# Kernel optimization log

Hardware: AMD Instinct MI355X
Metric: run time of the kernel (lower is better)

Reference implementation:

```python
"""One inference step of a 2-layer YOCO-style hybrid decoder trunk (mLSTM layer, then a
dilated sliding-window attention layer reading K/V produced once from the mLSTM output stream),
run for a prompt group and a sample group that share the same weights.

Inputs
  x_prompt      (BATCH, SEQ, D_MODEL)        new sequences, positions 0..SEQ-1
  x_sample      (DEC_BATCH, DEC_SEQ, D_MODEL) new tokens at positions PAST_LEN..PAST_LEN+DEC_SEQ-1
  state_mlstm_C (N_A_LAYERS, DEC_BATCH, MLSTM_HEADS, MLSTM_HEAD_DIM, MLSTM_HEAD_DIM) stabilised matrix memory
  state_mlstm_n (N_A_LAYERS, DEC_BATCH, MLSTM_HEADS, MLSTM_HEAD_DIM)                 stabilised normaliser
  state_mlstm_m (N_A_LAYERS, DEC_BATCH, MLSTM_HEADS)                                 running-max stabiliser
  cache_kv_w128 / cache_kv_w512 / cache_kv_w2048
                (DEC_BATCH, min(W, PAST_LEN), 2, GROUP_HEADS, ATTN_HEAD_DIM)
                last rows of the shared (QK-normed) keys [.,.,0] and values [.,.,1] of each head group
  weights (see setup_inputs)

Returns the tuple
  (y_prompt (BATCH, SEQ, D_MODEL), y_sample (DEC_BATCH, DEC_SEQ, D_MODEL),
   C_prompt (N_A_LAYERS, BATCH, H, Dh, Dh), n_prompt (N_A_LAYERS, BATCH, H, Dh), m_prompt (N_A_LAYERS, BATCH, H),
   C_sample (N_A_LAYERS, DEC_BATCH, H, Dh, Dh), n_sample (N_A_LAYERS, DEC_BATCH, H, Dh), m_sample (N_A_LAYERS, DEC_BATCH, H),
   kv128_prompt (BATCH, min(128, SEQ), 2, GH, HD), kv512_prompt (BATCH, min(512, SEQ), 2, GH, HD),
   kv2048_prompt (BATCH, min(2048, SEQ), 2, GH, HD),
   kv128_sample, kv512_sample, kv2048_sample (DEC_BATCH, DEC_SEQ, 2, GH, HD)  new rows to append to the window buffers)
"""
import math
import jax, jax.numpy as jnp
from jax import lax

D_MODEL = 1024
BATCH = 8
SEQ = 4096
DEPTH = 2
DEC_BATCH = 32
DEC_SEQ = 8
PAST_LEN = 16384

N_A_LAYERS = DEPTH // 2
N_B_LAYERS = DEPTH - N_A_LAYERS
MLSTM_HEADS = 4
MLSTM_INNER = 2 * D_MODEL
MLSTM_HEAD_DIM = MLSTM_INNER // MLSTM_HEADS
MLSTM_CHUNK = 64
GROUPS = ((128, 1), (512, 4), (2048, 16))
N_GROUPS = len(GROUPS)
GROUP_HEADS = 8
ATTN_HEAD_DIM = 64
N_Q_HEADS = N_GROUPS * GROUP_HEADS
ATTN_OUT = GROUP_HEADS * ATTN_HEAD_DIM
ATTN_BLOCK = 128
N_BUCKETS = 32
MAX_DISTANCE = 2048
EPS = 1e-6


def _rmsnorm(x, g):
    xf = x.astype(jnp.float32)
    y = xf * lax.rsqrt(jnp.mean(xf * xf, axis=-1, keepdims=True) + EPS)
    return (y * g.astype(jnp.float32)).astype(x.dtype)


def _t5_bucket(dist):
    exact = N_BUCKETS // 2
    d = jnp.maximum(dist, 1).astype(jnp.float32)
    large = exact + (jnp.log(d / exact) / math.log(MAX_DISTANCE / exact) * (N_BUCKETS - exact)).astype(jnp.int32)
    return jnp.where(dist < exact, dist, jnp.minimum(large, N_BUCKETS - 1))


def _mlstm_scan(q, k, v, ig, lf, C0, n0, m0):
    '''Chunkwise-parallel mLSTM, exactly equal to the per-token recurrence with running-max stabiliser.
    q, k, v: (B, T, H, Dh) f32; ig (log input gate), lf (log forget gate): (B, T, H) f32;
    C0 (B, H, Dh, Dh) stored as [key, value]; n0 (B, H, Dh); m0 (B, H).'''
    B, T, H, Dh = q.shape
    L = min(MLSTM_CHUNK, T)
    pad = (-T) % L
    if pad:
        q = jnp.pad(q, ((0, 0), (0, pad), (0, 0), (0, 0)))
        k = jnp.pad(k, ((0, 0), (0, pad), (0, 0), (0, 0)))
        v = jnp.pad(v, ((0, 0), (0, pad), (0, 0), (0, 0)))
        ig = jnp.pad(ig, ((0, 0), (0, pad), (0, 0)), constant_values=-jnp.inf)
        lf = jnp.pad(lf, ((0, 0), (0, pad), (0, 0)))
    nc = (T + pad) // L

    def chunks(a):
        a = a.reshape((B, nc, L) + a.shape[2:])
        return jnp.moveaxis(a, (1, 2), (0, 3))

    causal = jnp.tril(jnp.ones((L, L), dtype=bool))

    def step(carry, xs):
        C, n, m = carry
        qc, kc, vc, igc, lfc = xs
        b = jnp.cumsum(lfc, axis=-1)
        log_inter = b + m[..., None]
        log_d = jnp.where(causal, b[..., :, None] - b[..., None, :] + igc[..., None, :], -jnp.inf)
        m_t = jnp.maximum(log_inter, jnp.max(log_d, axis=-1))
        dmat = jnp.exp(log_d - m_t[..., None])
        inter = jnp.exp(log_inter - m_t)
        s = jnp.einsum('bhtd,bhsd->bhts', qc, kc) * dmat
        num = jnp.einsum('bhts,bhse->bhte', s, vc) + inter[..., None] * jnp.einsum('bhtd,bhde->bhte', qc, C)
        den = jnp.sum(s, axis=-1) + inter * jnp.einsum('bhtd,bhd->bht', qc, n)
        h = num / jnp.maximum(jnp.abs(den), jnp.exp(-m_t))[..., None]
        m_new = m_t[..., -1]
        w_in = jnp.exp(b[..., -1:] - b + igc - m_new[..., None])
        decay = jnp.exp(b[..., -1] + m - m_new)
        C_new = decay[..., None, None] * C + jnp.einsum('bhsd,bhse->bhde', kc * w_in[..., None], vc)
        n_new = decay[..., None] * n + jnp.einsum('bhsd,bhs->bhd', kc, w_in)
        return (C_new, n_new, m_new), h

    (C, n, m), hs = lax.scan(step, (C0, n0, m0), (chunks(q), chunks(k), chunks(v), chunks(ig), chunks(lf)))
    hs = jnp.moveaxis(hs, (0, 3), (1, 2)).reshape(B, nc * L, H, Dh)[:, :T]
    return hs, (C, n, m)


def _mlstm_layer(x, C0, n0, m0, norm_g, w_in, b_gates, h_gain, w_out):
    f32 = jnp.float32
    B, T, _ = x.shape
    H, Dh, DI = MLSTM_HEADS, MLSTM_HEAD_DIM, MLSTM_INNER
    p = _rmsnorm(x, norm_g) @ w_in
    q, k, v, o, z = (p[..., i * DI:(i + 1) * DI] for i in range(5))
    gates = p[..., 5 * DI:].astype(f32) + b_gates.astype(f32)
    ig = gates[..., :H]
    lf = jax.nn.log_sigmoid(gates[..., H:])
    heads = lambda a: a.astype(f32).reshape(B, T, H, Dh)
    h, (C, n, m) = _mlstm_scan(heads(q), heads(k) * (Dh ** -0.5), heads(v), ig, lf,
                               C0.astype(f32), n0.astype(f32), m0.astype(f32))
    h = h * lax.rsqrt(jnp.mean(h * h, axis=-1, keepdims=True) + EPS)
    h = h.reshape(B, T, DI) * h_gain.astype(f32)
    y = (h * jax.nn.sigmoid(o.astype(f32)) * jax.nn.silu(z.astype(f32))).astype(x.dtype) @ w_out
    return x + y, C, n, m


def _shared_kv(x, norm_g, w_kv, k_gain):
    B, T, _ = x.shape
    p = _rmsnorm(x, norm_g) @ w_kv
    k = _rmsnorm(p[..., :N_Q_HEADS * ATTN_HEAD_DIM].reshape(B, T, N_Q_HEADS, ATTN_HEAD_DIM), k_gain)
    v = p[..., N_Q_HEADS * ATTN_HEAD_DIM:].reshape(B, T, N_Q_HEADS, ATTN_HEAD_DIM)
    return k, v


def _b_query(x, norm_g, w_in, q_gain):
    B, T, _ = x.shape
    p = _rmsnorm(x, norm_g) @ w_in
    q = _rmsnorm(p[..., :N_Q_HEADS * ATTN_HEAD_DIM].reshape(B, T, N_Q_HEADS, ATTN_HEAD_DIM), q_gain)
    z = p[..., N_Q_HEADS * ATTN_HEAD_DIM:]
    return q, z


def _group_prompt(q, k, v, bias_tab, win, dil):
    '''Causal dilated window attention over a full sequence: keys at distances 0, dil, ..., win.
    Positions are split into residue classes mod dil; each class is a plain causal window of
    win//dil keys, evaluated in banded 128-query blocks against (previous, current) key blocks.'''
    B, T, GH, HD = q.shape
    J = win // dil
    span = dil * ATTN_BLOCK
    Tp = -(-T // span) * span
    pad = Tp - T
    S = Tp // dil
    nb = S // ATTN_BLOCK
    padt = lambda a: jnp.pad(a, ((0, 0), (0, pad), (0, 0), (0, 0)))

    def blocks(a):
        a = a.reshape(B, S, dil, GH, HD).transpose(0, 2, 1, 3, 4)
        return a.reshape(B * dil, nb, ATTN_BLOCK, GH, HD)

    def with_prev(a):
        prev = jnp.concatenate([jnp.zeros_like(a[:, :1]), a[:, :-1]], axis=1)
        return jnp.concatenate([prev, a], axis=2)

    qb = blocks(padt(q))
    kc = with_prev(blocks(padt(k)))
    vc = with_prev(blocks(padt(v)))
    qi = jnp.arange(ATTN_BLOCK)[:, None]
    kj = jnp.arange(2 * ATTN_BLOCK)[None, :]
    rel = qi + ATTN_BLOCK - kj
    band = (rel >= 0) & (rel <= J)
    valid = band[None] & ((jnp.arange(nb) > 0)[:, None, None] | (kj >= ATTN_BLOCK)[None])
    bias = bias_tab.astype(jnp.float32)[_t5_bucket(jnp.clip(rel, 0, J) * dil)]
    s = jnp.einsum('bnqhd,bnkhd->bnhqk', qb, kc).astype(jnp.float32) * (HD ** -0.5)
    s = s + jnp.moveaxis(bias, -1, 0)[None, None]
    s = jnp.where(valid[None, :, None], s, -jnp.inf)
    lse = jax.nn.logsumexp(s, axis=-1)
    p = jnp.exp(s - lse[..., None])
    o = jnp.einsum('bnhqk,bnkhd->bnqhd', p.astype(vc.dtype), vc)
    o = o.reshape(B, dil, S, GH, HD).transpose(0, 2, 1, 3, 4).reshape(B, Tp, GH, HD)[:, :T]
    lse = jnp.moveaxis(lse, 2, 3).reshape(B, dil, S, GH).transpose(0, 2, 1, 3).reshape(B, Tp, GH)[:, :T]
    return o, lse


def _group_sample(q, k_new, v_new, buf, bias_tab, win, dil):
    '''New tokens attend to strided keys gathered from (window buffer ++ new rows).'''
    B, S, GH, HD = q.shape
    L = buf.shape[1]
    J = win // dil
    k_all = jnp.concatenate([buf[:, :, 0].astype(k_new.dtype), k_new], axis=1)
    v_all = jnp.concatenate([buf[:, :, 1].astype(v_new.dtype), v_new], axis=1)
    j = jnp.arange(J + 1)
    idx = L + jnp.arange(S)[:, None] - dil * j[None, :]
    valid = idx >= 0
    idx = jnp.maximum(idx, 0)
    kg = k_all[:, idx]
    vg = v_all[:, idx]
    bias = bias_tab.astype(jnp.float32)[_t5_bucket(dil * j)]
    s = jnp.einsum('bshd,bsjhd->bshj', q, kg).astype(jnp.float32) * (HD ** -0.5) + bias.T[None, None]
    s = jnp.where(valid[None, :, None, :], s, -jnp.inf)
    lse = jax.nn.logsumexp(s, axis=-1)
    p = jnp.exp(s - lse[..., None])
    o = jnp.einsum('bshj,bsjhd->bshd', p.astype(vg.dtype), vg)
    return o, lse


def _merge(x, outs, lses, z, w_out):
    B, T, _ = x.shape
    w = jax.nn.softmax(jnp.stack(lses, axis=0), axis=0)
    o = jnp.sum(w[..., None] * jnp.stack(outs, axis=0).astype(jnp.float32), axis=0)
    y = (o.reshape(B, T, ATTN_OUT) * jax.nn.silu(z.astype(jnp.float32))).astype(x.dtype) @ w_out
    return x + y


def _dilated_layer_prompt(x, k, v, norm_g, w_in, q_gain, rel_bias, w_out):
    q, z = _b_query(x, norm_g, w_in, q_gain)
    outs, lses = [], []
    for g, (win, dil) in enumerate(GROUPS):
        sl = slice(g * GROUP_HEADS, (g + 1) * GROUP_HEADS)
        o, lse = _group_prompt(q[:, :, sl], k[:, :, sl], v[:, :, sl], rel_bias[:, sl], win, dil)
        outs.append(o)
        lses.append(lse)
    return _merge(x, outs, lses, z, w_out)


def _dilated_layer_sample(x, k, v, bufs, norm_g, w_in, q_gain, rel_bias, w_out):
    q, z = _b_query(x, norm_g, w_in, q_gain)
    outs, lses = [], []
    for g, (win, dil) in enumerate(GROUPS):
        sl = slice(g * GROUP_HEADS, (g + 1) * GROUP_HEADS)
        o, lse = _group_sample(q[:, :, sl], k[:, :, sl], v[:, :, sl], bufs[g], rel_bias[:, sl], win, dil)
        outs.append(o)
        lses.append(lse)
    return _merge(x, outs, lses, z, w_out)


def _window_rows(k, v, g):
    win = GROUPS[g][0]
    sl = slice(g * GROUP_HEADS, (g + 1) * GROUP_HEADS)
    rows = min(win, k.shape[1])
    return jnp.stack([k[:, -rows:, sl], v[:, -rows:, sl]], axis=2)


def _new_rows(k, v, g):
    sl = slice(g * GROUP_HEADS, (g + 1) * GROUP_HEADS)
    return jnp.stack([k[:, :, sl], v[:, :, sl]], axis=2)


def setup_inputs(seed: int = 0) -> dict:
    key = jax.random.key(seed)
    ks = jax.random.split(key, 24)
    f32 = jnp.float32
    nrm = lambda kk, shape, scale=1.0: scale * jax.random.normal(kk, shape, f32)
    H, Dh, DI = MLSTM_HEADS, MLSTM_HEAD_DIM, MLSTM_INNER
    QW = N_Q_HEADS * ATTN_HEAD_DIM
    wl = [min(w, PAST_LEN) for w, _ in GROUPS]
    b_gates = jnp.concatenate([nrm(ks[11], (N_A_LAYERS, H), 0.1),
                               jnp.linspace(3.0, 6.0, H)[None, :] + nrm(ks[12], (N_A_LAYERS, H), 0.1)], axis=-1)
    return {
        'x_prompt': nrm(ks[0], (BATCH, SEQ, D_MODEL)),
        'x_sample': nrm(ks[1], (DEC_BATCH, DEC_SEQ, D_MODEL)),
        'state_mlstm_C': nrm(ks[2], (N_A_LAYERS, DEC_BATCH, H, Dh, Dh), Dh ** -0.5),
        'state_mlstm_n': nrm(ks[3], (N_A_LAYERS, DEC_BATCH, H, Dh), Dh ** -0.5),
        'state_mlstm_m': nrm(ks[4], (N_A_LAYERS, DEC_BATCH, H)),
        'cache_kv_w128': nrm(ks[5], (DEC_BATCH, wl[0], 2, GROUP_HEADS, ATTN_HEAD_DIM)),
        'cache_kv_w512': nrm(ks[6], (DEC_BATCH, wl[1], 2, GROUP_HEADS, ATTN_HEAD_DIM)),
        'cache_kv_w2048': nrm(ks[7], (DEC_BATCH, wl[2], 2, GROUP_HEADS, ATTN_HEAD_DIM)),
        'norm_a': 1.0 + nrm(ks[8], (N_A_LAYERS, D_MODEL), 0.02),
        'w_in_a': nrm(ks[9], (N_A_LAYERS, D_MODEL, 5 * DI + 2 * H), D_MODEL ** -0.5),
        'b_gates_a': b_gates,
        'hnorm_a': 1.0 + nrm(ks[10], (N_A_LAYERS, DI), 0.02),
        'w_out_a': nrm(ks[13], (N_A_LAYERS, DI, D_MODEL), DI ** -0.5),
        'norm_kv': 1.0 + nrm(ks[14], (D_MODEL,), 0.02),
        'w_kv': nrm(ks[15], (D_MODEL, 2 * QW), D_MODEL ** -0.5),
        'k_norm': 1.0 + nrm(ks[16], (ATTN_HEAD_DIM,), 0.02),
        'norm_b': 1.0 + nrm(ks[17], (N_B_LAYERS, D_MODEL), 0.02),
        'w_in_b': nrm(ks[18], (N_B_LAYERS, D_MODEL, QW + ATTN_OUT), D_MODEL ** -0.5),
        'q_norm': 1.0 + nrm(ks[19], (N_B_LAYERS, ATTN_HEAD_DIM), 0.02),
        'rel_bias': nrm(ks[20], (N_BUCKETS, N_Q_HEADS), 0.5),
        'w_out_b': nrm(ks[21], (N_B_LAYERS, ATTN_OUT, D_MODEL), ATTN_OUT ** -0.5),
    }


def reference(x_prompt, x_sample, state_mlstm_C, state_mlstm_n, state_mlstm_m,
              cache_kv_w128, cache_kv_w512, cache_kv_w2048,
              norm_a, w_in_a, b_gates_a, hnorm_a, w_out_a,
              norm_kv, w_kv, k_norm,
              norm_b, w_in_b, q_norm, rel_bias, w_out_b):
    f32 = jnp.float32
    bufs = (cache_kv_w128, cache_kv_w512, cache_kv_w2048)
    n_p = x_prompt.shape[0]
    xp, xs = x_prompt, x_sample
    Cp, Np, Mp, Cs, Ns, Ms = [], [], [], [], [], []
    kp = vp = ks = vs = None
    for layer in range(DEPTH):
        if layer < N_A_LAYERS:
            a = (norm_a[layer], w_in_a[layer], b_gates_a[layer], hnorm_a[layer], w_out_a[layer])
            zero_C = jnp.zeros((n_p, MLSTM_HEADS, MLSTM_HEAD_DIM, MLSTM_HEAD_DIM), f32)
            zero_n = jnp.zeros((n_p, MLSTM_HEADS, MLSTM_HEAD_DIM), f32)
            zero_m = jnp.zeros((n_p, MLSTM_HEADS), f32)
            xp, c, n, m = _mlstm_layer(xp, zero_C, zero_n, zero_m, *a)
            Cp.append(c)
            Np.append(n)
            Mp.append(m)
            xs, c, n, m = _mlstm_layer(xs, state_mlstm_C[layer], state_mlstm_n[layer], state_mlstm_m[layer], *a)
            Cs.append(c)
            Ns.append(n)
            Ms.append(m)
            if layer == N_A_LAYERS - 1:
                kp, vp = _shared_kv(xp, norm_kv, w_kv, k_norm)
                ks, vs = _shared_kv(xs, norm_kv, w_kv, k_norm)
        else:
            i = layer - N_A_LAYERS
            b = (norm_b[i], w_in_b[i], q_norm[i], rel_bias, w_out_b[i])
            xp = _dilated_layer_prompt(xp, kp, vp, *b)
            xs = _dilated_layer_sample(xs, ks, vs, bufs, *b)
    kv128_p, kv512_p, kv2048_p = [_window_rows(kp, vp, g) for g in range(N_GROUPS)]
    kv128_s, kv512_s, kv2048_s = [_new_rows(ks, vs, g) for g in range(N_GROUPS)]
    return (xp, xs, jnp.stack(Cp), jnp.stack(Np), jnp.stack(Mp), jnp.stack(Cs), jnp.stack(Ns), jnp.stack(Ms),
            kv128_p, kv512_p, kv2048_p, kv128_s, kv512_s, kv2048_s)
```

## Files before the change

kernel.hip:

```cpp
#include <hip/hip_runtime.h>
#include <hip/hip_cooperative_groups.h>
#include <cstdio>
#include <cstdint>
namespace cg = cooperative_groups;

#define GAS __attribute__((address_space(1)))
#define LAS __attribute__((address_space(3)))
#define DI __device__ __forceinline__
typedef unsigned short bf16;
typedef short bf16x8 __attribute__((ext_vector_type(8)));
typedef short s16x4 __attribute__((ext_vector_type(4)));
typedef float f32x4 __attribute__((ext_vector_type(4)));
typedef float f32x2 __attribute__((ext_vector_type(2)));
typedef float f32x16 __attribute__((ext_vector_type(16)));
typedef unsigned v4u __attribute__((ext_vector_type(4)));
typedef unsigned v2u __attribute__((ext_vector_type(2)));
#define LDS_WAIT() asm volatile("s_waitcnt lgkmcnt(0)" ::: "memory")
#define VM_WAIT() asm volatile("s_waitcnt vmcnt(0)" ::: "memory")
#define MFMA32(a, b, c) __builtin_amdgcn_mfma_f32_32x32x16_bf16((a), (b), (c), 0, 0, 0)
#define MFMA16(a, b, c) __builtin_amdgcn_mfma_f32_16x16x32_bf16((a), (b), (c), 0, 0, 0)

typedef __bf16 bf16x2_t __attribute__((ext_vector_type(2)));
DI unsigned pk2(float lo, float hi) { return __builtin_bit_cast(unsigned, __builtin_convertvector((f32x2){lo, hi}, bf16x2_t)); }
DI unsigned f2bf(float f) { return pk2(f, 0.f) & 0xffffu; }
DI float bf_lo(unsigned u) { return __builtin_bit_cast(float, u << 16); }
DI float bf_hi(unsigned u) { return __builtin_bit_cast(float, u & 0xffff0000u); }
DI float xsum16(float s) { float a = s, b = s; asm("s_nop 1\n\tv_permlane16_swap_b32 %0, %1" : "+v"(a), "+v"(b)); return a + b; }
DI float xsum32(float s) { float a = s, b = s; asm("s_nop 1\n\tv_permlane32_swap_b32 %0, %1" : "+v"(a), "+v"(b)); return a + b; }
DI float xmax16(float s) { float a = s, b = s; asm("s_nop 1\n\tv_permlane16_swap_b32 %0, %1" : "+v"(a), "+v"(b)); return fmaxf(a, b); }
DI float xmax32(float s) { float a = s, b = s; asm("s_nop 1\n\tv_permlane32_swap_b32 %0, %1" : "+v"(a), "+v"(b)); return fmaxf(a, b); }
DI float wave_sum(float v) {
#pragma unroll
    for (int o = 1; o < 16; o <<= 1) v += __shfl_xor(v, o);
    return xsum32(xsum16(v));
}
DI int lane_id() { int l; asm volatile("v_mbcnt_lo_u32_b32 %0, -1, 0\n\tv_mbcnt_hi_u32_b32 %0, -1, %0" : "=v"(l)); return l; }
DI float fsigmoid(float x) { return __builtin_amdgcn_rcpf(1.0f + __builtin_amdgcn_exp2f(-1.4426950408889634f * x)); }
DI float fgate(float o, float z) { return z * __builtin_amdgcn_rcpf((1.0f + __builtin_amdgcn_exp2f(-1.4426950408889634f * o)) * (1.0f + __builtin_amdgcn_exp2f(-1.4426950408889634f * z))); }

constexpr int D = 1024, BATCH = 8, SEQ = 4096, DECB = 32, DECS = 8;
constexpr int TP = BATCH * SEQ, TS = DECB * DECS, M = TP + TS;
constexpr int NH = 4, DI_ = 2048, DH = 512;
constexpr int NP1 = 5 * DI_;
constexpr int WIN_LD = NP1 + 2 * NH;
constexpr int QW = 1536, N2 = 2 * QW + QW + 512;
constexpr int HD = 64, GH = 8, NQH = 24, AOUT = 512;
constexpr float EPS = 1e-6f;

constexpr size_t O_Y = 0;
constexpr size_t O_CP = (size_t)M * D;
constexpr size_t O_NP = O_CP + (size_t)BATCH * NH * DH * DH;
constexpr size_t O_MP = O_NP + (size_t)BATCH * NH * DH;
constexpr size_t O_CS = O_MP + BATCH * NH;
constexpr size_t O_NS = O_CS + (size_t)DECB * NH * DH * DH;
constexpr size_t O_MS = O_NS + (size_t)DECB * NH * DH;
constexpr size_t O_KV128P = O_MS + DECB * NH;
constexpr size_t O_KV512P = O_KV128P + (size_t)BATCH * 128 * 1024;
constexpr size_t O_KV2048P = O_KV512P + (size_t)BATCH * 512 * 1024;
constexpr size_t O_KV128S = O_KV2048P + (size_t)BATCH * 2048 * 1024;
constexpr size_t O_KV512S = O_KV128S + (size_t)TS * 1024;
constexpr size_t O_KV2048S = O_KV512S + (size_t)TS * 1024;
constexpr size_t O_END = O_KV2048S + (size_t)TS * 1024;

constexpr size_t MiB = 1u << 20;
constexpr size_t WS_CTL = 0;
constexpr size_t WS_WA = 1 * MiB;
constexpr size_t WS_WOA = 21 * MiB;
constexpr size_t WS_W2 = 25 * MiB;
constexpr size_t WS_WOB = 35 * MiB;
constexpr size_t WS_XN = 36 * MiB;
constexpr size_t WS_GATES = 101 * MiB;
constexpr size_t WS_RNORM = 103 * MiB;
constexpr size_t WS_HSS = 966 * MiB;
constexpr size_t WS_SS1 = 124 * MiB;
constexpr size_t WS_A3 = 127 * MiB;
constexpr size_t WS_P1 = 256 * MiB;
constexpr size_t WS_KVQZ = 256 * MiB;
constexpr size_t WS_OG = 579 * MiB;
constexpr size_t WS_LSE = 676 * MiB;
constexpr size_t WS_A5 = 680 * MiB;
constexpr size_t WS_SCALG = 901 * MiB;
constexpr size_t WS_NEED = 984 * MiB;

constexpr size_t P1_V = (size_t)TP * 4096, P1_PART = (size_t)TP * 2048, P1_S = P1_V + 3 * P1_PART;
constexpr int LDS_BYTES = 163840;
constexpr int NTHR = 512;

struct Params { const float* in[21]; float* out; unsigned char* ws; };


typedef GAS unsigned gu32;
#define XB_TMO      128
#define XB_XCNT(j)  (256  + 64 * (j))
#define XB_XSUB(j)  (1280 + 64 * (j))
#define XB_XGEN(j)  (2304 + 64 * (j))
#define XB_TOP      3328
#define XB_TOPGEN   3392
#define XCD_BAR_WORDS 3456
#define XB_SPIN_CAP (1u << 18)

__device__ __forceinline__ unsigned xb_ld(unsigned* p)              { return __hip_atomic_load(p, __ATOMIC_RELAXED, __HIP_MEMORY_SCOPE_AGENT); }
__device__ __forceinline__ unsigned xb_add(unsigned* p, unsigned v) { return __hip_atomic_fetch_add(p, v, __ATOMIC_RELAXED, __HIP_MEMORY_SCOPE_AGENT); }
__device__ __forceinline__ unsigned xb_xcc_id() { return (unsigned)__builtin_amdgcn_s_getreg((3 << 11) | 20) & 0xFu; }
#define XB_SPIN(cond, bar) do { unsigned _sp = 0; while (cond) { __builtin_amdgcn_s_sleep(1); \
    if ((++_sp & 255u) == 0u) { if (xb_ld(&(bar)[XB_TMO])) break; if (_sp > XB_SPIN_CAP) { atomicAdd(&(bar)[XB_TMO], 1u); break; } } } } while (0)

struct XcdBarrier {
    unsigned* bar; unsigned x;
    volatile LAS unsigned* st;
};

__device__ __forceinline__ XcdBarrier xcd_barrier_post(unsigned* bar, volatile LAS unsigned* st) {
    XcdBarrier b; b.bar = bar; b.x = xb_xcc_id(); b.st = st;
    if (threadIdx.x == 0) (void)xb_add(&bar[XB_XCNT(b.x)], 1u);
    return b;
}
__device__ __forceinline__ void xcd_barrier_complete(unsigned* bar, unsigned x, unsigned& nloc, unsigned& nx) {
    const unsigned G = gridDim.x * gridDim.y * gridDim.z;
    unsigned sum, cnt, mine, sp = 0u;
    for (;;) {
        sum = 0u; cnt = 0u; mine = 0u;
#pragma unroll
        for (unsigned j = 0; j < 16; ++j) { const unsigned c = xb_ld(&bar[XB_XCNT(j)]); sum += c; cnt += (c > 0u) ? 1u : 0u; mine = (j == x) ? c : mine; }
        if (sum == G) break;
        __builtin_amdgcn_s_sleep(1);
        if ((++sp & 255u) == 0u) { if (xb_ld(&bar[XB_TMO])) break; if (sp > XB_SPIN_CAP) { atomicAdd(&bar[XB_TMO], 1u); break; } }
    }
    nloc = mine > 0u ? mine : 1u; nx = cnt > 0u ? cnt : 1u;
}

__device__ __forceinline__ void xcd_barrier(const XcdBarrier& b) {
    asm volatile("s_waitcnt vmcnt(0)" ::: "memory");
    __syncthreads();
    if (threadIdx.x == 0) {
        unsigned* bar = b.bar;
        __builtin_amdgcn_s_waitcnt(0);
        unsigned nloc = b.st[0], nx = b.st[1];
        if (nloc == 0u) { xcd_barrier_complete(bar, b.x, nloc, nx); b.st[0] = nloc; b.st[1] = nx; }
        const unsigned old = xb_add(&bar[XB_XSUB(b.x)], 1u);
        const unsigned gen = old / nloc;
        if (old + 1u == (gen + 1u) * nloc) {
            __builtin_amdgcn_fence(__ATOMIC_RELEASE, "agent");
            asm volatile("s_waitcnt vmcnt(0)" ::: "memory");
            const unsigned og = xb_add(&bar[XB_TOP], 1u);
            const unsigned tg = og / nx;
            if (og + 1u == (tg + 1u) * nx) xb_add(&bar[XB_TOPGEN], 1u);
            else XB_SPIN(xb_ld(&bar[XB_TOPGEN]) == tg, bar);
            __builtin_amdgcn_fence(__ATOMIC_ACQUIRE, "agent");
            xb_add(&bar[XB_XGEN(b.x)], 1u);
            asm volatile("s_waitcnt vmcnt(0)" ::: "memory");
        } else {
            XB_SPIN(xb_ld(&bar[XB_XGEN(b.x)]) == gen, bar);
            __builtin_amdgcn_fence(__ATOMIC_ACQUIRE, "agent");
            asm volatile("s_waitcnt vmcnt(0)" ::: "memory");
        }
    }
    __syncthreads();
}

namespace pg8 {
constexpr int BM = 256, BK = 64, HALF = 128, HTB = HALF * BK * 2, STAGE_BYTES = 8 * HTB, NXCD = 8, WGM = 8;
constexpr int XTAB = STAGE_BYTES;
__host__ __device__ __forceinline__ int lds_byte(int r, int c) { const int st = (r >> 4) * 2 + (c >> 5), rr = r & 15, cc = c & 31, ob = rr * 64 + cc * 2; return st * 1024 + (ob ^ (((ob >> 9) & 1) << 5)); }
__host__ __device__ __forceinline__ void stage_rc(int b, int& R, int& C) { const int st = b / 1024, sb = b % 1024, swz = sb ^ (((sb >> 9) & 1) << 5); R = (st >> 1) * 16 + swz / 64; C = (st & 1) * 32 + (swz % 64) / 2; }
__host__ __device__ __forceinline__ int perm32(int rho) { const int n = rho >> 4, i = rho & 15; return 8 * (i >> 2) + 4 * n + (i & 3); }

struct Unit { int pm, pn; };
struct Gemm { const bf16* A; const bf16* Bt; int M, N, K; };
struct StaticOrder {
    int nM, nN, nwg, G, c;
    __device__ void init(int M_, int N_, int G_, int c_) { nM = M_ / BM; nN = N_ / BM; nwg = nM * nN; G = G_; c = c_; }
    __device__ bool next(int i, Unit& u) const {
        const long L = (long)i * G + c; if (L >= nwg) return false;
        int wgid = (int)L; { const int q = nwg / NXCD, r = nwg % NXCD, xcd = wgid % NXCD, off = wgid / NXCD; wgid = (xcd < r ? xcd * (q + 1) : r * (q + 1) + (xcd - r) * q) + off; }
        const int nig = WGM * nN, gid = wgid / nig, fm = gid * WGM, gsz = (nM - fm) < WGM ? (nM - fm) : WGM;
        u.pm = fm + ((wgid % nig) % gsz); u.pn = (wgid % nig) / gsz; return true;
    }
};
DI unsigned cvt_pk_bf16(float lo, float hi) { return pk2(lo, hi); }

template <class Epi, bool ALIGN_EPI, bool SP2>
DI void gemm_phase(LAS unsigned char* lds, const Gemm g, const StaticOrder& S, const Epi& E, int wv) {
    int tid_ = (wv << 6) | lane_id(); asm volatile("" : "+v"(tid_)); const int tid = tid_, wid = __builtin_amdgcn_readfirstlane(tid >> 6), lane = tid & 63, wr = wid >> 2, wc = wid & 3, fr = lane & 15, fq = lane >> 4;
    const int K = g.K, nt = K / BK;
    unsigned voffA[2], voffB[2];
#pragma unroll
    for (int i = 0; i < 2; ++i) { int R, C; stage_rc(tid * 16 + i * 8192, R, C); const int Rb = Epi::PERM ? ((R & ~31) + perm32(R & 31)) : R;
        voffA[i] = (unsigned)(R * K + C) * 2u; voffB[i] = (unsigned)(Rb * K + C) * 2u; }
    const size_t kstep = (size_t)(BK * 2);
    const size_t hstep = (size_t)HALF * K * 2;
    const size_t tstep = 2 * hstep;
    const unsigned ldsw = (unsigned)wid * 1024u;
    const int aoff = lds_byte(wr * 64 + fr, fq * 8), boff = lds_byte(wc * 32 + fr, fq * 8);
#define PG8_SA(b, h) (((b) * 2 + (h)) * HTB)
#define PG8_SB(b, h) ((4 + (b) * 2 + (h)) * HTB)
#define PG8_STAGE(bufoff, gbase, voff) do { _Pragma("unroll") for (int _i = 0; _i < 2; ++_i) \
        __builtin_amdgcn_global_load_lds((const unsigned*)((const char*)(gbase) + (voff)[_i]), (LAS unsigned*)(lds + (bufoff) + ldsw + _i * 8192), 16, 0, 0); } while (0)
#define PG8_LDA(dst, b, h) do { _Pragma("unroll") for (int m = 0; m < 4; ++m) _Pragma("unroll") for (int k = 0; k < 2; ++k) dst[m][k] = *(const LAS bf16x8*)(lds + PG8_SA(b, h) + aoff + m * 2048 + k * 1024); } while (0)
#define PG8_LDB(dst, b, h) do { _Pragma("unroll") for (int n = 0; n < 2; ++n) _Pragma("unroll") for (int k = 0; k < 2; ++k) dst[n][k] = *(const LAS bf16x8*)(lds + PG8_SB(b, h) + boff + n * 2048 + k * 1024); } while (0)
#define PG8_MMA(ai, bj, At, Bt) do { __builtin_amdgcn_s_setprio(1); _Pragma("unroll") for (int m = 0; m < 4; ++m) _Pragma("unroll") for (int n = 0; n < 2; ++n) _Pragma("unroll") for (int k = 0; k < 2; ++k) \
        acc[ai][bj][m][n] = __builtin_amdgcn_mfma_f32_16x16x32_bf16(Bt[n][k], At[m][k], acc[ai][bj][m][n], 0, 0, 0); __builtin_amdgcn_s_setprio(0); } while (0)
#define PG8_WAIT_V(n) asm volatile("s_waitcnt vmcnt(" #n ")" ::: "memory")
#define PG8_WAIT_L(n) asm volatile("s_waitcnt lgkmcnt(" #n ")" ::: "memory")
#define PG8_BAR __builtin_amdgcn_s_barrier()
#define PG8_SCHED __builtin_amdgcn_sched_barrier(0)
    Unit cur, nxt; int ui = 0;
    if (!S.next(0, cur)) return;
    f32x4 acc[2][2][4][2];
#pragma unroll
    for (int a = 0; a < 2; ++a)
#pragma unroll
        for (int b = 0; b < 2; ++b)
#pragma unroll
            for (int m = 0; m < 4; ++m)
#pragma unroll
                for (int n = 0; n < 2; ++n) acc[a][b][m][n] = (f32x4){0.f, 0.f, 0.f, 0.f};
    bf16x8 At[4][2], B0[2][2], B1[2][2];
    const char* cA = (const char*)g.A + (size_t)cur.pm * tstep; const char* cB = (const char*)g.Bt + (size_t)cur.pn * tstep;
    if constexpr (Epi::HAS_PREP) E.prep(cur, 0, lds, tid);
    if constexpr (SP2) {
        PG8_STAGE(PG8_SB(0, 0), cB, voffB); PG8_STAGE(PG8_SB(0, 1), cB + hstep, voffB); PG8_STAGE(PG8_SA(0, 0), cA, voffA); PG8_STAGE(PG8_SA(0, 1), cA + hstep, voffA);
        if (wr == 1) PG8_BAR;
        PG8_WAIT_V(2); PG8_BAR;
        PG8_STAGE(PG8_SB(1, 0), cB + kstep, voffB); PG8_STAGE(PG8_SA(1, 0), cA + kstep, voffA); PG8_STAGE(PG8_SB(1, 1), cB + hstep + kstep, voffB);
        PG8_WAIT_V(6); PG8_BAR;
    } else {
        PG8_STAGE(PG8_SB(0, 0), cB, voffB); PG8_STAGE(PG8_SA(0, 0), cA, voffA); PG8_STAGE(PG8_SB(0, 1), cB + hstep, voffB); PG8_STAGE(PG8_SA(0, 1), cA + hstep, voffA);
        if (wr == 1) PG8_BAR;
        PG8_WAIT_V(4); PG8_BAR;
        PG8_STAGE(PG8_SB(1, 0), cB + kstep, voffB); PG8_STAGE(PG8_SA(1, 0), cA + kstep, voffA); PG8_STAGE(PG8_SB(1, 1), cB + hstep + kstep, voffB);
        PG8_WAIT_V(6); PG8_BAR;
    }
    for (;;) {
        const bool has_next = S.next(ui + 1, nxt);
        const char* nA = has_next ? (const char*)g.A + (size_t)nxt.pm * tstep : cA; const char* nB = has_next ? (const char*)g.Bt + (size_t)nxt.pn * tstep : cB;
        for (int t = 0; t < nt; t += 2) {
            const bool last = (t == nt - 2);
            const char* a1 = cA + (size_t)(t + 1) * kstep;
            const char* a2 = last ? nA : cA + (size_t)(t + 2) * kstep; const char* b2 = last ? nB : cB + (size_t)(t + 2) * kstep;
            const char* a3 = a2 + kstep; const char* b3 = b2 + kstep;
            if constexpr (Epi::HAS_PREP) { if (last && has_next) E.prep(nxt, ui + 1, lds, tid); }
            if constexpr (SP2) {
            PG8_LDB(B0, 0, 0); PG8_LDB(B1, 0, 1); PG8_SCHED; PG8_LDA(At, 0, 0); PG8_STAGE(PG8_SA(1, 1), a1 + hstep, voffA);
            PG8_WAIT_V(8); PG8_WAIT_L(0); PG8_BAR; PG8_MMA(0, 0, At, B0); PG8_MMA(0, 1, At, B1); PG8_BAR; PG8_SCHED;
            PG8_LDA(At, 0, 1); PG8_STAGE(PG8_SB(0, 0), b2, voffB); PG8_STAGE(PG8_SB(0, 1), b2 + hstep, voffB); PG8_STAGE(PG8_SA(0, 0), a2, voffA);
            PG8_WAIT_V(8); PG8_WAIT_L(0); PG8_BAR; PG8_MMA(1, 0, At, B0); PG8_MMA(1, 1, At, B1); PG8_BAR; PG8_SCHED;
            PG8_LDB(B0, 1, 0); PG8_LDB(B1, 1, 1); PG8_SCHED; PG8_LDA(At, 1, 0); PG8_STAGE(PG8_SA(0, 1), a2 + hstep, voffA);
            PG8_WAIT_V(8); PG8_WAIT_L(0); PG8_BAR; PG8_MMA(0, 0, At, B0); PG8_MMA(0, 1, At, B1); PG8_BAR; PG8_SCHED;
            PG8_LDA(At, 1, 1); PG8_STAGE(PG8_SB(1, 0), b3, voffB); PG8_STAGE(PG8_SB(1, 1), b3 + hstep, voffB); PG8_STAGE(PG8_SA(1, 0), a3, voffA);
            PG8_WAIT_V(8); PG8_WAIT_L(0); PG8_BAR; PG8_MMA(1, 0, At, B0); PG8_MMA(1, 1, At, B1); PG8_BAR; PG8_SCHED;
            } else {
            PG8_LDB(B0, 0, 0); PG8_SCHED; PG8_LDA(At, 0, 0); PG8_STAGE(PG8_SA(1, 1), a1 + hstep, voffA);
            PG8_WAIT_L(8); PG8_BAR; PG8_WAIT_L(0); PG8_MMA(0, 0, At, B0); PG8_BAR; PG8_SCHED;
            PG8_LDB(B1, 0, 1); PG8_STAGE(PG8_SB(0, 0), b2, voffB);
            PG8_BAR; PG8_WAIT_L(0); PG8_MMA(0, 1, At, B1); PG8_BAR;
            PG8_LDA(At, 0, 1); PG8_STAGE(PG8_SA(0, 0), a2, voffA);
            PG8_BAR; PG8_WAIT_L(0); PG8_MMA(1, 0, At, B0); PG8_BAR; PG8_SCHED;
            PG8_STAGE(PG8_SB(0, 1), b2 + hstep, voffB);
            PG8_WAIT_V(6); PG8_BAR; PG8_MMA(1, 1, At, B1); PG8_BAR;
            PG8_LDB(B0, 1, 0); PG8_SCHED; PG8_LDA(At, 1, 0); PG8_STAGE(PG8_SA(0, 1), a2 + hstep, voffA);
            PG8_WAIT_L(8); PG8_BAR; PG8_WAIT_L(0); PG8_MMA(0, 0, At, B0); PG8_BAR; PG8_SCHED;
            PG8_LDB(B1, 1, 1); PG8_STAGE(PG8_SB(1, 0), b3, voffB);
            PG8_BAR; PG8_WAIT_L(0); PG8_MMA(0, 1, At, B1); PG8_BAR;
            PG8_LDA(At, 1, 1); PG8_STAGE(PG8_SA(1, 0), a3, voffA);
            PG8_BAR; PG8_WAIT_L(0); PG8_MMA(1, 0, At, B0); PG8_BAR; PG8_SCHED;
            PG8_STAGE(PG8_SB(1, 1), b3 + hstep, voffB);
            PG8_WAIT_V(6); PG8_BAR; PG8_MMA(1, 1, At, B1); PG8_BAR;
            }
            if constexpr (Epi::RESCALE) { if ((((t + 2) & 7) == 0) && !last) E.rescale(acc, ((t + 2) >> 3) - 1, ui, lds, wr, fr); }
        }
        if constexpr (ALIGN_EPI) { if (wr == 0) PG8_BAR; }
        E(acc, cur, ui, lds, wr, wc, fr, fq);
        if (!has_next) break;
#pragma unroll
        for (int a = 0; a < 2; ++a)
#pragma unroll
            for (int b = 0; b < 2; ++b)
#pragma unroll
                for (int m = 0; m < 4; ++m)
#pragma unroll
                    for (int n = 0; n < 2; ++n) acc[a][b][m][n] = (f32x4){0.f, 0.f, 0.f, 0.f};
        cur = nxt; cA = nA; cB = nB; ++ui;
        if constexpr (ALIGN_EPI) { if (wr == 1) PG8_BAR; }
    }
    PG8_WAIT_V(0);
    if constexpr (!ALIGN_EPI) { if (wr == 0) PG8_BAR; }
    PG8_BAR;
#undef PG8_SA
#undef PG8_SB
#undef PG8_STAGE
#undef PG8_LDA
#undef PG8_LDB
#undef PG8_MMA
#undef PG8_WAIT_V
#undef PG8_WAIT_L
#undef PG8_BAR
#undef PG8_SCHED
}


constexpr int XSCR = XTAB + 8192;
DI void wave_xpose(LAS unsigned char* scr, int fr, int c0, int c1, v4u p0, v4u p1, int lane, v4u& o0, v4u& o1) {
    *(LAS v4u*)(scr + fr * 128 + ((c0 ^ (fr & 7)) << 4)) = p0;
    *(LAS v4u*)(scr + fr * 128 + ((c1 ^ (fr & 7)) << 4)) = p1;
    asm volatile("s_waitcnt lgkmcnt(0)" ::: "memory");
    const int r = lane >> 3, c = lane & 7;
    o0 = *(const LAS v4u*)(scr + r * 128 + ((c ^ (r & 7)) << 4));
    o1 = *(const LAS v4u*)(scr + (r + 8) * 128 + ((c ^ (r & 7)) << 4));
    asm volatile("s_waitcnt lgkmcnt(0)" ::: "memory");
}
struct EpiP1 {
    static constexpr bool PERM = true, HAS_PREP = false, RESCALE = false;
    bf16* O; int ldc;
    DI void prep(const Unit&, int, LAS unsigned char*, int) const {}
    DI void rescale(f32x4 (&)[2][2][4][2], int, int, LAS unsigned char*, int, int) const {}
    DI void operator()(const f32x4 (&acc)[2][2][4][2], const Unit& u, int, LAS unsigned char* lds, int wr, int wc, int fr, int fq) const {
        const int lane = fr + 16 * fq, wid = wr * 4 + wc;
        LAS unsigned char* scr = lds + XSCR + wid * 2048;
        const int rr = lane >> 3, cc = lane & 7;
        const int col = u.pn * BM + 64 * wc + 8 * cc;
        const int part = col >> 11, hh = (col >> 9) & 3, d = col & 511;
#pragma unroll
        for (int ai = 0; ai < 2; ++ai)
#pragma unroll
            for (int m = 0; m < 4; ++m) { const f32x4 a0 = acc[ai][0][m][0], a1 = acc[ai][0][m][1], b0 = acc[ai][1][m][0], b1 = acc[ai][1][m][1];
                v4u p0, p1; p0.x = cvt_pk_bf16(a0[0], a0[1]); p0.y = cvt_pk_bf16(a0[2], a0[3]); p0.z = cvt_pk_bf16(a1[0], a1[1]); p0.w = cvt_pk_bf16(a1[2], a1[3]);
                p1.x = cvt_pk_bf16(b0[0], b0[1]); p1.y = cvt_pk_bf16(b0[2], b0[3]); p1.z = cvt_pk_bf16(b1[0], b1[1]); p1.w = cvt_pk_bf16(b1[2], b1[3]);
                v4u o[2]; wave_xpose(scr, fr, fq, 4 + fq, p0, p1, lane, o[0], o[1]);
#pragma unroll
                for (int h = 0; h < 2; ++h) { const int row = u.pm * BM + ai * HALF + wr * 64 + m * 16 + rr + 8 * h; size_t off;
                    if (row >= TP) off = P1_S + (size_t)(row - TP) * NP1 + col;
                    else { const int b = row >> 12, c = (row >> 6) & 63, t = row & 63;
                        if (part < 2) off = ((((size_t)(4 * c + (d >> 7)) * 32 + (b * 4 + hh)) * 2) + part) * 8192 + t * 128 + (d & 127);
                        else off = P1_V + (size_t)(part - 2) * P1_PART + (((size_t)c * 32 + (b * 4 + hh)) * 8 + (d >> 6)) * 4096 + t * 64 + (d & 63); }
                    *(v4u*)(O + off) = o[h]; } }
    }
};

struct EpiG3 {
    static constexpr bool PERM = false, HAS_PREP = true, RESCALE = true;
    const float* hss;
    const bf16* xn; const float* rnorm;
    float* out;
    bf16* xb;
    float* ss1;
    DI void prep(const Unit& u, int ui, LAS unsigned char* lds, int tid) const {
        LAS float* T = (LAS float*)(lds + XTAB + (ui & 1) * 4096);
        if (tid < 256) {
            const float* p = hss + (size_t)(u.pm * BM + tid) * 32; float f[4];
#pragma unroll
            for (int h = 0; h < 4; ++h) { float s = 0.f;
#pragma unroll
                for (int j = 0; j < 2; ++j) { const f32x4 v = *(const f32x4*)(p + h * 8 + j * 4); s += (v[0] + v[1]) + (v[2] + v[3]); }
                f[h] = __builtin_amdgcn_rsqf(s * (1.0f / 512.0f) + EPS); }
            *(LAS f32x4*)(T + tid * 4) = (f32x4){f[0] / f[1], f[1] / f[2], f[2] / f[3], f[3]};
        }
        asm volatile("s_waitcnt vmcnt(0) lgkmcnt(0)" ::: "memory"); __builtin_amdgcn_s_barrier(); asm volatile("" ::: "memory");
    }
    DI void rescale(f32x4 (&acc)[2][2][4][2], int seg, int ui, LAS unsigned char* lds, int wr, int fr) const {
        const LAS float* T = (const LAS float*)(lds + XTAB + (ui & 1) * 4096);
#pragma unroll
        for (int ai = 0; ai < 2; ++ai)
#pragma unroll
            for (int m = 0; m < 4; ++m) { const float r = T[(ai * HALF + wr * 64 + m * 16 + fr) * 4 + seg];
#pragma unroll
                for (int bj = 0; bj < 2; ++bj)
#pragma unroll
                    for (int n = 0; n < 2; ++n) acc[ai][bj][m][n] = acc[ai][bj][m][n] * r; }
    }
    DI void operator()(const f32x4 (&acc)[2][2][4][2], const Unit& u, int ui, LAS unsigned char* lds, int wr, int wc, int fr, int fq) const {
        const LAS float* T = (const LAS float*)(lds + XTAB + (ui & 1) * 4096);
        const int lane = fr + 16 * fq, wid = wr * 4 + wc;
        LAS unsigned char* scr = lds + XSCR + wid * 2048;
        const int rr = lane >> 3, cc = lane & 7;
        v2u xv[2][2][2]; float rn[2][2];
        auto xoff = [&](int ai, int m, int bj, int h) -> size_t { return (size_t)(u.pm * BM + ai * HALF + wr * 64 + m * 16 + rr + 8 * h) * D + u.pn * BM + bj * HALF + wc * 32 + 4 * cc; };
#pragma unroll
        for (int h = 0; h < 2; ++h) { rn[0][h] = rnorm[u.pm * BM + wr * 64 + rr + 8 * h];
#pragma unroll
            for (int bj = 0; bj < 2; ++bj) xv[0][bj][h] = *(const v2u*)(xn + xoff(0, 0, bj, h)); }
#pragma unroll
        for (int gi = 0; gi < 8; ++gi) { const int ai = gi >> 2, m = gi & 3;
            if (gi < 7) {
#pragma unroll
                for (int h = 0; h < 2; ++h) { rn[(gi + 1) & 1][h] = rnorm[u.pm * BM + ((gi + 1) >> 2) * HALF + wr * 64 + ((gi + 1) & 3) * 16 + rr + 8 * h];
#pragma unroll
                    for (int bj = 0; bj < 2; ++bj) xv[(gi + 1) & 1][bj][h] = *(const v2u*)(xn + xoff((gi + 1) >> 2, (gi + 1) & 3, bj, h)); } }
            const float r = T[(ai * HALF + wr * 64 + m * 16 + fr) * 4 + 3];
            float ssq[2] = {0.f, 0.f};
#pragma unroll
            for (int bj = 0; bj < 2; ++bj) { v4u o0, o1;
                wave_xpose(scr, fr, fq, 4 + fq, __builtin_bit_cast(v4u, acc[ai][bj][m][0] * r), __builtin_bit_cast(v4u, acc[ai][bj][m][1] * r), lane, o0, o1);
#pragma unroll
                for (int h = 0; h < 2; ++h) { const int row = u.pm * BM + ai * HALF + wr * 64 + m * 16 + rr + 8 * h; const int c = u.pn * BM + bj * HALF + wc * 32 + 4 * cc;
                    const v2u xq = xv[gi & 1][bj][h]; const float rnh = rn[gi & 1][h];
                    const f32x4 o = (f32x4){bf_lo(xq.x), bf_hi(xq.x), bf_lo(xq.y), bf_hi(xq.y)} * rnh + __builtin_bit_cast(f32x4, h ? o1 : o0);
                    ssq[h] += (o[0] * o[0] + o[1] * o[1]) + (o[2] * o[2] + o[3] * o[3]);
                    v2u w; w.x = cvt_pk_bf16(o[0], o[1]); w.y = cvt_pk_bf16(o[2], o[3]); *(v2u*)(xb + (size_t)row * D + c) = w; } }
#pragma unroll
            for (int h = 0; h < 2; ++h) { float s = ssq[h]; s += __shfl_xor(s, 1); s += __shfl_xor(s, 2); s += __shfl_xor(s, 4);
                if (cc == 0) ss1[(size_t)(u.pm * BM + ai * HALF + wr * 64 + m * 16 + rr + 8 * h) * 16 + u.pn * 4 + wc] = s; }
        }
    }
};

struct EpiG4 {
    static constexpr bool PERM = true, HAS_PREP = true, RESCALE = false;
    const float* ss1;
    const float* kgain; const float* qgain;
    bf16* O;
    float* out;
    DI void prep(const Unit& u, int ui, LAS unsigned char* lds, int tid) const {
        LAS float* T = (LAS float*)(lds + XTAB + (ui & 1) * 4096);
        if (tid < 256) { const float* p = ss1 + (size_t)(u.pm * BM + tid) * 16; float s = 0.f;
#pragma unroll
            for (int j = 0; j < 4; ++j) { const f32x4 v = *(const f32x4*)(p + j * 4); s += (v[0] + v[1]) + (v[2] + v[3]); }
            T[tid] = __builtin_amdgcn_rsqf(s * (1.0f / 1024.0f) + EPS); }
        asm volatile("s_waitcnt vmcnt(0) lgkmcnt(0)" ::: "memory"); __builtin_amdgcn_s_barrier(); asm volatile("" ::: "memory");
    }
    DI void rescale(f32x4 (&)[2][2][4][2], int, int, LAS unsigned char*, int, int) const {}
    DI void operator()(const f32x4 (&acc)[2][2][4][2], const Unit& u, int ui, LAS unsigned char* lds, int wr, int wc, int fr, int fq) const {
        const LAS float* T = (const LAS float*)(lds + XTAB + (ui & 1) * 4096);
        const int pn = u.pn; const int kind = pn < 6 ? 0 : (pn < 12 ? 1 : (pn < 18 ? 2 : 3));
        const bool normed = (kind == 0 || kind == 2);
        const float* gp = (kind == 0) ? kgain : qgain;
        f32x4 gv[2][2];
#pragma unroll
        for (int bj = 0; bj < 2; ++bj)
#pragma unroll
            for (int n = 0; n < 2; ++n) gv[bj][n] = normed ? *(const f32x4*)(gp + 32 * bj + 8 * fq + 4 * n) : (f32x4){1.f, 1.f, 1.f, 1.f};
        const int lcol = pn * BM + 64 * wc + 8 * fq;
        const int head = (kind < 2) ? ((pn - 6 * kind) * 4 + wc) : 0;
        const int grp = head >> 3, hs = head & 7;
        const int wrows = grp == 0 ? 128 : (grp == 1 ? 512 : 2048);
        const size_t obase_p = grp == 0 ? O_KV128P : (grp == 1 ? O_KV512P : O_KV2048P);
        const size_t obase_s = grp == 0 ? O_KV128S : (grp == 1 ? O_KV512S : O_KV2048S);
#pragma unroll
        for (int ai = 0; ai < 2; ++ai)
#pragma unroll
            for (int m = 0; m < 4; ++m) { const int rl = ai * HALF + wr * 64 + m * 16 + fr; const int row = u.pm * BM + rl; const float rs = T[rl];
                f32x4 x[2][2]; float ssq = 0.f;
#pragma unroll
                for (int bj = 0; bj < 2; ++bj)
#pragma unroll
                    for (int n = 0; n < 2; ++n) { x[bj][n] = acc[ai][bj][m][n] * rs; ssq += (x[bj][n][0] * x[bj][n][0] + x[bj][n][1] * x[bj][n][1]) + (x[bj][n][2] * x[bj][n][2] + x[bj][n][3] * x[bj][n][3]); }
                if (normed) { ssq = xsum32(xsum16(ssq)); const float hr = __builtin_amdgcn_rsqf(ssq * (1.0f / 64.0f) + EPS);
#pragma unroll
                    for (int bj = 0; bj < 2; ++bj)
#pragma unroll
                        for (int n = 0; n < 2; ++n) x[bj][n] = x[bj][n] * hr * gv[bj][n]; }
                bf16* rowp = O + (size_t)row * N2 + lcol;
#pragma unroll
                for (int bj = 0; bj < 2; ++bj) { v4u w; w.x = cvt_pk_bf16(x[bj][0][0], x[bj][0][1]); w.y = cvt_pk_bf16(x[bj][0][2], x[bj][0][3]); w.z = cvt_pk_bf16(x[bj][1][0], x[bj][1][1]); w.w = cvt_pk_bf16(x[bj][1][2], x[bj][1][3]);
                    *(v4u*)(rowp + 32 * bj) = w; }
                if (kind < 2) {
                    float* dst = nullptr;
                    if (row >= TP) dst = out + obase_s + (size_t)(row - TP) * 1024 + kind * 512 + hs * 64;
                    else { const int b = row >> 12, t = row & 4095; if (t >= SEQ - wrows) dst = out + obase_p + ((size_t)b * wrows + (t - (SEQ - wrows))) * 1024 + kind * 512 + hs * 64; }
                    if (dst) {
#pragma unroll
                        for (int bj = 0; bj < 2; ++bj)
#pragma unroll
                            for (int n = 0; n < 2; ++n) *(f32x4*)(dst + 32 * bj + 8 * fq + 4 * n) = x[bj][n]; }
                }
                asm volatile("" ::: "memory"); }
    }
};

struct EpiG5 {
    static constexpr bool PERM = false, HAS_PREP = false, RESCALE = false;
    float* out; const bf16* xb;
    DI void prep(const Unit&, int, LAS unsigned char*, int) const {}
    DI void rescale(f32x4 (&)[2][2][4][2], int, int, LAS unsigned char*, int, int) const {}
    DI void operator()(const f32x4 (&acc)[2][2][4][2], const Unit& u, int, LAS unsigned char* lds, int wr, int wc, int fr, int fq) const {
        const int lane = fr + 16 * fq, wid = wr * 4 + wc;
        LAS unsigned char* scr = lds + XSCR + wid * 2048;
        const int rr = lane >> 3, cc = lane & 7;
        v2u xv[2][2][2];
        auto xoff = [&](int ai, int m, int bj, int h) -> size_t { return (size_t)(u.pm * BM + ai * HALF + wr * 64 + m * 16 + rr + 8 * h) * D + u.pn * BM + bj * HALF + wc * 32 + 4 * cc; };
#pragma unroll
        for (int bj = 0; bj < 2; ++bj)
#pragma unroll
            for (int h = 0; h < 2; ++h) xv[0][bj][h] = *(const v2u*)(xb + xoff(0, 0, bj, h));
#pragma unroll
        for (int gi = 0; gi < 8; ++gi) { const int ai = gi >> 2, m = gi & 3;
            if (gi < 7) {
#pragma unroll
                for (int bj = 0; bj < 2; ++bj)
#pragma unroll
                    for (int h = 0; h < 2; ++h) xv[(gi + 1) & 1][bj][h] = *(const v2u*)(xb + xoff((gi + 1) >> 2, (gi + 1) & 3, bj, h)); }
#pragma unroll
            for (int bj = 0; bj < 2; ++bj) { v4u o0, o1;
                wave_xpose(scr, fr, fq, 4 + fq, __builtin_bit_cast(v4u, acc[ai][bj][m][0]), __builtin_bit_cast(v4u, acc[ai][bj][m][1]), lane, o0, o1);
#pragma unroll
                for (int h = 0; h < 2; ++h) { const v2u xq = xv[gi & 1][bj][h]; const f32x4 x1 = (f32x4){bf_lo(xq.x), bf_hi(xq.x), bf_lo(xq.y), bf_hi(xq.y)};
                    *(f32x4*)(out + xoff(ai, m, bj, h)) = x1 + __builtin_bit_cast(f32x4, h ? o1 : o0); } }
        }
    }
};
}

DI void p0_tr_item(const float* W, int ldw, int ncol0, int K, const float* gain, float cscale, bf16* WT, int drow0, LAS float* scr, int kb, int lane) {
    const int k0 = 64 * kb;
    f32x4 wv_[8];
#pragma unroll
    for (int i = 0; i < 8; ++i) wv_[i] = *(const f32x4*)(W + (size_t)(k0 + 8 * i + (lane >> 3)) * ldw + ncol0 + 4 * (lane & 7));
#pragma unroll
    for (int i = 0; i < 8; ++i) { const int kk = 8 * i + (lane >> 3); const float gsc = (gain ? gain[k0 + kk] : 1.0f) * cscale; LAS float* d = scr + kk * 33 + 4 * (lane & 7);
        d[0] = wv_[i][0] * gsc; d[1] = wv_[i][1] * gsc; d[2] = wv_[i][2] * gsc; d[3] = wv_[i][3] * gsc; }
    LDS_WAIT(); asm volatile("" ::: "memory");
    const int c = lane & 7;
#pragma unroll
    for (int j = 0; j < 4; ++j) { const int n = (lane >> 3) + 8 * j; const LAS float* s = scr + (8 * c) * 33 + n;
        v4u o; o.x = pk2(s[0 * 33], s[1 * 33]); o.y = pk2(s[2 * 33], s[3 * 33]); o.z = pk2(s[4 * 33], s[5 * 33]); o.w = pk2(s[6 * 33], s[7 * 33]);
        *(v4u*)(WT + (size_t)(drow0 + n) * K + k0 + 8 * c) = o; }
    LDS_WAIT(); asm volatile("" ::: "memory");
}

DI void p0_phase(const Params& P, LAS unsigned char* lds, int vcu, int G, int wv) {
    int tid_ = (wv << 6) | lane_id(); asm volatile("" : "+v"(tid_)); const int tid = tid_, lane = tid & 63, wave = __builtin_amdgcn_readfirstlane(tid >> 6);
    unsigned char* ws = P.ws;
    const float* norm_a = P.in[8]; const float* w_in_a = P.in[9]; const float* b_gates = P.in[10]; const float* hnorm_a = P.in[11]; const float* w_out_a = P.in[12];
    const float* norm_kv = P.in[13]; const float* w_kv = P.in[14]; const float* norm_b = P.in[16]; const float* w_in_b = P.in[17]; const float* w_out_b = P.in[20];
    LAS float* WG = (LAS float*)(lds + 98304);
    for (int i = tid; i < 8 * 1024; i += NTHR) { const int k = i >> 3, g = i & 7; WG[g * 1024 + k] = w_in_a[(size_t)k * WIN_LD + NP1 + g] * norm_a[k]; }
    LAS float* scr = (LAS float*)(lds + wave * 8704);
    const int gw = vcu * 8 + wave, NGW = G * 8;
    constexpr int I_A = 16 * 320, I_OA = 32 * 32, I_2 = 16 * 160, I_OB = 8 * 32, NIT = I_A + I_OA + I_2 + I_OB;
    for (int it = gw; it < NIT; it += NGW) {
        int r = it;
        if (r < I_A) { const int kb = r / 320, nb = r % 320, n0 = 32 * nb; const float cs = (n0 >= 2048 && n0 < 4096) ? 0.04419417382415922f : 1.0f;
            { const int unit = n0 >> 8, l0 = n0 & 255, wc = l0 >> 6, bj = (l0 >> 5) & 1; const int drow = unit * 256 + 128 * bj + 32 * wc;
              p0_tr_item(w_in_a, WIN_LD, n0, 1024, norm_a, cs, (bf16*)(ws + WS_WA), drow, scr, kb, lane); } continue; } r -= I_A;
        if (r < I_OA) { const int kb = r / 32, nb = r % 32; p0_tr_item(w_out_a, 1024, 32 * nb, 2048, hnorm_a, 1.0f, (bf16*)(ws + WS_WOA), 32 * nb, scr, kb, lane); continue; } r -= I_OA;
        if (r < I_2) { const int kb = r / 160, nb = r % 160, n0 = 32 * nb; const int unit = n0 >> 8, l0 = n0 & 255, wc = l0 >> 6, bj = (l0 >> 5) & 1; const int drow = unit * 256 + 128 * bj + 32 * wc;
            if (n0 < 3072) p0_tr_item(w_kv, 3072, n0, 1024, norm_kv, 1.0f, (bf16*)(ws + WS_W2), drow, scr, kb, lane);
            else p0_tr_item(w_in_b, 2048, n0 - 3072, 1024, norm_b, 1.0f, (bf16*)(ws + WS_W2), drow, scr, kb, lane);
            continue; } r -= I_2;
        { const int kb = r / 32, nb = r % 32; p0_tr_item(w_out_b, 1024, 32 * nb, 512, nullptr, 1.0f, (bf16*)(ws + WS_WOB), 32 * nb, scr, kb, lane); }
    }
    __syncthreads();
    bf16* XN = (bf16*)(ws + WS_XN); float* GATES = (float*)(ws + WS_GATES);
    f32x4 nx[2][4];
    auto rowload = [&](int mA, f32x4 (&dst)[2][4]) {
#pragma unroll
        for (int u = 0; u < 2; ++u) { int m = mA + u * NGW; if (m >= M) m = mA;
            const float* xrow = (m < TP) ? (P.in[0] + (size_t)m * D) : (P.in[1] + (size_t)(m - TP) * D);
            const f32x4* xr = (const f32x4*)xrow + lane;
#pragma unroll
            for (int j = 0; j < 4; ++j) dst[u][j] = xr[64 * j]; } };
    if (gw < M) rowload(gw, nx);
    for (int m0 = gw; m0 < M; m0 += 2 * NGW) {
        const int m1 = m0 + NGW; const bool has1 = m1 < M;
        f32x4 v[2][4]; float s[2] = {0.f, 0.f};
#pragma unroll
        for (int u = 0; u < 2; ++u)
#pragma unroll
            for (int j = 0; j < 4; ++j) v[u][j] = nx[u][j];
        if (m0 + 2 * NGW < M) rowload(m0 + 2 * NGW, nx);
#pragma unroll
        for (int u = 0; u < 2; ++u)
#pragma unroll
            for (int j = 0; j < 4; ++j) s[u] += (v[u][j][0] * v[u][j][0] + v[u][j][1] * v[u][j][1]) + (v[u][j][2] * v[u][j][2] + v[u][j][3] * v[u][j][3]);
        float ga[2][8];
#pragma unroll
        for (int g = 0; g < 8; ++g) {
#pragma unroll
            for (int u = 0; u < 2; ++u) ga[u][g] = 0.f;
#pragma unroll
            for (int j = 0; j < 4; ++j) { const f32x4 w = *(const LAS f32x4*)(WG + g * 1024 + 4 * lane + 256 * j);
#pragma unroll
                for (int u = 0; u < 2; ++u) ga[u][g] += (v[u][j][0] * w[0] + v[u][j][1] * w[1]) + (v[u][j][2] * w[2] + v[u][j][3] * w[3]); } }
#pragma unroll
        for (int o = 1; o < 16; o <<= 1) {
#pragma unroll
            for (int u = 0; u < 2; ++u) { s[u] += __shfl_xor(s[u], o);
#pragma unroll
                for (int g = 0; g < 8; ++g) ga[u][g] += __shfl_xor(ga[u][g], o); } }
#pragma unroll
        for (int u = 0; u < 2; ++u) { s[u] = xsum32(xsum16(s[u]));
#pragma unroll
            for (int g = 0; g < 8; ++g) ga[u][g] = xsum32(xsum16(ga[u][g])); }
#pragma unroll
        for (int u = 0; u < 2; ++u) { if (u == 1 && !has1) break; const int m = u ? m1 : m0;
            const float rnm = sqrtf(s[u] * (1.0f / D) + EPS); const float rstd = 1.0f / rnm;
            if (lane == 0) ((float*)(ws + WS_RNORM))[m] = rnm;
            unsigned long long* o8 = (unsigned long long*)(XN + (size_t)m * D) + lane;
#pragma unroll
            for (int j = 0; j < 4; ++j) o8[64 * j] = (unsigned long long)pk2(v[u][j][0] * rstd, v[u][j][1] * rstd) | ((unsigned long long)pk2(v[u][j][2] * rstd, v[u][j][3] * rstd) << 32);
            if (lane < 8) { float val = 0.f;
#pragma unroll
                for (int g = 0; g < 8; ++g) val = (lane == g) ? ga[u][g] : val;
                val = val * rstd + b_gates[lane];
                if (lane >= 4) val = fminf(val, 0.f) - log1pf(__expf(-fabsf(val)));
                GATES[(size_t)m * 8 + lane] = val; } }
    }
}

namespace scan {
#define TR4(r0, r1, r2, r3, base, o0, o1, o2, o3) asm volatile( \
    "ds_read_b64_tr_b16 %0, %4 offset:%5\n\tds_read_b64_tr_b16 %1, %4 offset:%6\n\tds_read_b64_tr_b16 %2, %4 offset:%7\n\tds_read_b64_tr_b16 %3, %4 offset:%8\n\ts_waitcnt lgkmcnt(0)" \
    : "=&v"(r0), "=&v"(r1), "=&v"(r2), "=&v"(r3) : "v"(base), "i"(o0), "i"(o1), "i"(o2), "i"(o3) : "memory")

DI bf16x8 cat8(s16x4 lo, s16x4 hi) { return __builtin_shufflevector(lo, hi, 0, 1, 2, 3, 4, 5, 6, 7); }

}
namespace scan2 {
constexpr int RING = 0;
constexpr int VSB = 98304;
constexpr int PS = 114688;
constexpr int SCAL = 122880;
constexpr int RS = 131072;
constexpr int QN = 131584;
constexpr int NVEC = 131840;
constexpr int NBF = 133888;
constexpr int LEND = 135936;
constexpr int ATILE = 136192;
constexpr int SSQ = 144384;
constexpr int LEND2 = 145408;
constexpr int OT = 145408, ZT = 153600;
constexpr int LEND3 = 161792;
static_assert(LEND3 <= LDS_BYTES - 32 && LEND + 16 <= ATILE, "scan2 LDS map");


#define SC2_STORE_TILE(cprev) do { if (!DRY) { const size_t rb_ = rowb + (size_t)(cprev) * 64; \
        _Pragma("unroll") for (int i_ = 0; i_ < 2; ++i_) { const int t_ = 16 * wave + (lane >> 3) + 8 * i_, k_ = lane & 7; \
            v4u v_ = *(const LAS v4u*)(lds + ATILE + t_ * 128 + ((k_ ^ ((t_ & 15) >> 1)) << 4)); if (t_ & 1) v_ = (v4u){v_.z, v_.w, v_.x, v_.y}; \
            *(v4u*)(A3 + (rb_ + t_) * DI_ + h * 512 + es * 64 + 8 * k_) = v_; } \
        if (lane < 16) { const int t_ = 16 * wave + lane; const LAS float* sq_ = (const LAS float*)(lds + SSQ); \
            HSS[(rb_ + t_) * 32 + h * 8 + es] = (sq_[t_] + sq_[64 + t_]) + (sq_[128 + t_] + sq_[192 + t_]); } } } while (0)
#ifndef SC2_NOPIN
#define SC2_W() do { asm volatile("s_waitcnt lgkmcnt(0)" ::: "memory"); __builtin_amdgcn_sched_barrier(0); } while (0)
#define SC2_SB() __builtin_amdgcn_sched_barrier(0)
#else
#define SC2_W() do {} while (0)
#define SC2_SB() do {} while (0)
#endif
DI int fsw(int r) { return ((r & 3) << 1) | ((r >> 2) & 1) | (r & 8); }
DI bf16x8 cat8(s16x4 lo, s16x4 hi) { return __builtin_shufflevector(lo, hi, 0, 1, 2, 3, 4, 5, 6, 7); }
#define SC2_BAR() do { asm volatile("" ::: "memory"); __builtin_amdgcn_s_barrier(); asm volatile("" ::: "memory"); } while (0)
#define TR2(r0, r1, base, o0, o1) asm volatile("ds_read_b64_tr_b16 %0, %2 offset:%3\n\tds_read_b64_tr_b16 %1, %2 offset:%4\n\ts_waitcnt lgkmcnt(0)" \
    : "=&v"(r0), "=&v"(r1) : "v"(base), "i"(o0), "i"(o1) : "memory")
#define TR8(r0, r1, r2, r3, r4, r5, r6, r7, b0, b1, b2, b3, o0, o1) asm volatile( \
    "ds_read_b64_tr_b16 %0, %8 offset:%12\n\tds_read_b64_tr_b16 %1, %8 offset:%13\n\tds_read_b64_tr_b16 %2, %9 offset:%12\n\tds_read_b64_tr_b16 %3, %9 offset:%13\n\t" \
    "ds_read_b64_tr_b16 %4, %10 offset:%12\n\tds_read_b64_tr_b16 %5, %10 offset:%13\n\tds_read_b64_tr_b16 %6, %11 offset:%12\n\tds_read_b64_tr_b16 %7, %11 offset:%13\n\ts_waitcnt lgkmcnt(0)" \
    : "=&v"(r0), "=&v"(r1), "=&v"(r2), "=&v"(r3), "=&v"(r4), "=&v"(r5), "=&v"(r6), "=&v"(r7) : "v"(b0), "v"(b1), "v"(b2), "v"(b3), "i"(o0), "i"(o1) : "memory")

#define TR8N(r0, r1, r2, r3, r4, r5, r6, r7, b0, b1, b2, b3, o0, o1) asm volatile( \
    "ds_read_b64_tr_b16 %0, %8 offset:%12\n\tds_read_b64_tr_b16 %1, %8 offset:%13\n\tds_read_b64_tr_b16 %2, %9 offset:%12\n\tds_read_b64_tr_b16 %3, %9 offset:%13\n\t" \
    "ds_read_b64_tr_b16 %4, %10 offset:%12\n\tds_read_b64_tr_b16 %5, %10 offset:%13\n\tds_read_b64_tr_b16 %6, %11 offset:%12\n\tds_read_b64_tr_b16 %7, %11 offset:%13" \
    : "=&v"(r0), "=&v"(r1), "=&v"(r2), "=&v"(r3), "=&v"(r4), "=&v"(r5), "=&v"(r6), "=&v"(r7) : "v"(b0), "v"(b1), "v"(b2), "v"(b3), "i"(o0), "i"(o1) : "memory")
#define WAIT8(r0, r1, r2, r3, r4, r5, r6, r7) do { asm volatile("s_waitcnt lgkmcnt(0)" : "+v"(r0), "+v"(r1), "+v"(r2), "+v"(r3), "+v"(r4), "+v"(r5), "+v"(r6), "+v"(r7) :: "memory"); __builtin_amdgcn_sched_barrier(0); } while (0)
template <int MODE>
DI void prompt_scan(const Params& P, LAS unsigned char* lds, int item, int wv) {
    constexpr bool DRY = MODE != 0, NO_C = MODE == 2 || MODE == 5 || MODE >= 6, NO_LOAD = MODE == 3 || MODE >= 8, NO_S = MODE == 4 || MODE == 2 || MODE >= 6, NO_EPI = MODE == 8;
    int tid_ = (wv << 6) | lane_id(); asm volatile("" : "+v"(tid_)); const int tid = tid_, lane = tid & 63, wave = __builtin_amdgcn_readfirstlane(tid >> 6);
    const int pair = (item & 7) * 4 + (item >> 6), es = (item >> 3) & 7;
    const int b = pair >> 2, h = pair & 3;
    const int qpair = (MODE == 7) ? 0 : ((MODE == 6) ? ((b * 4 + h + es * 4) & 31) : (b * 4 + h));
    unsigned char* ws = P.ws; float* out = P.out;
    const bf16* P1 = (const bf16*)(ws + WS_P1); const float* GATES = (const float*)(ws + WS_GATES);
    float* SCG = (float*)(ws + WS_SCALG) + (size_t)item * 64 * 1024;
    bf16* A3 = (bf16*)(ws + WS_A3); float* HSS = (float*)(ws + WS_HSS);
    const size_t rowb = (size_t)b * SEQ;
    const unsigned lbase = (unsigned)(uintptr_t)lds;

    __syncthreads();
    for (int i = tid; i < (LEND - PS) / 16; i += NTHR) *(LAS v4u*)(lds + PS + i * 16) = (v4u){0u, 0u, 0u, 0u};
    float m_final;
    {
        LAS float* TG = (LAS float*)(lds + 0); LAS float* TM = (LAS float*)(lds + 16384); LAS float* TMP = (LAS float*)(lds + 32768);
        float lf[8], ig[8];
#pragma unroll
        for (int k = 0; k < 8; ++k) { const float* gp = GATES + (rowb + tid * 8 + k) * 8; ig[k] = gp[h]; lf[k] = gp[4 + h]; }
        float g[8]; float run = 0.f;
#pragma unroll
        for (int k = 0; k < 8; ++k) { run += lf[k]; g[k] = run; }
        float x = run;
#pragma unroll
        for (int o = 1; o < 64; o <<= 1) { const float y = __shfl_up(x, o); if (lane >= o) x += y; }
        if (lane == 63) TMP[wave] = x;
        __syncthreads();
        float woff = 0.f;
        for (int w = 0; w < wave; ++w) woff += TMP[w];
        const float off = woff + x - run;
        float a[8]; float cm = -INFINITY;
#pragma unroll
        for (int k = 0; k < 8; ++k) { g[k] += off; cm = fmaxf(cm, ig[k] - g[k]); a[k] = cm; }
        float y = cm;
#pragma unroll
        for (int o = 1; o < 64; o <<= 1) { const float z = __shfl_up(y, o); if (lane >= o) y = fmaxf(y, z); }
        if (lane == 63) TMP[8 + wave] = y;
        __syncthreads();
        float pm = -INFINITY;
        for (int w = 0; w < wave; ++w) pm = fmaxf(pm, TMP[8 + w]);
        const float yprev = __shfl_up(y, 1); if (lane > 0) pm = fmaxf(pm, yprev);
        float mm[8];
#pragma unroll
        for (int k = 0; k < 8; ++k) { mm[k] = g[k] + fmaxf(0.f, fmaxf(pm, a[k])); TG[tid * 8 + k] = g[k]; TM[tid * 8 + k] = mm[k]; }
        __syncthreads();
        const int c = tid >> 3, t0 = c * 64;
        const float Gp = (c > 0) ? TG[t0 - 1] : 0.f, Mp = (c > 0) ? TM[t0 - 1] : 0.f, Gl = TG[t0 + 63], Ml = TM[t0 + 63];
        float* sc = SCG + (size_t)c * 1024;
#pragma unroll
        for (int k = 0; k < 8; ++k) { const int i = (tid & 7) * 8 + k;
            sc[i] = g[k] - mm[k]; sc[64 + i] = g[k] - ig[k]; sc[128 + i] = __expf(g[k] - Gp + Mp - mm[k]); sc[192 + i] = __expf(Gl - g[k] + ig[k] - Ml); sc[256 + i] = __expf(-mm[k]); }
        if ((tid & 7) == 0) sc[320] = __expf(Gl - Gp + Mp - Ml);
        m_final = TM[4095];
        if (tid == 0) *(LAS float*)(lds + LEND) = m_final;
        VM_WAIT();
        __syncthreads();
    }

#define SC2_GEOM() const int ln_ = lane_id(); const int x15 = ln_ & 15, g4 = ln_ >> 4, q4 = (ln_ & 15) >> 2, p4 = ln_ & 3, r31 = ln_ & 31, hh = ln_ >> 5; const int fx = fsw(x15); \
    unsigned ktrow[2]; int ktbase[2]; \
    _Pragma("unroll") for (int r2 = 0; r2 < 2; ++r2) { const int s15 = (8 * (g4 & 1) + q4 + 4 * r2) & 15; ktrow[r2] = (unsigned)((8 * g4 + q4 + 4 * r2) * 256 + 8 * (p4 & 1)); ktbase[r2] = (p4 >> 1) ^ fsw(s15); } \
    (void)r31; (void)hh; (void)fx; (void)ktrow; (void)ktbase; (void)x15;
    if (wave < 4) {
        const int e0 = 16 * wave;
        f32x4 C[32]; f32x4 Y[4];
#pragma unroll
        for (int i = 0; i < 32; ++i) C[i] = (f32x4){0.f, 0.f, 0.f, 0.f};
#pragma unroll
        for (int i = 0; i < 4; ++i) Y[i] = (f32x4){0.f, 0.f, 0.f, 0.f};
        bf16x8 Bw[2];
        SC2_BAR();
        int slot = 0;
        for (int c = 0; c <= 64; ++c) {
            SC2_GEOM();
            const unsigned vfb = lbase + (unsigned)((8 * g4 + q4) * 128 + (e0 + 4 * p4) * 2);
            const size_t row0 = rowb + (size_t)(c - 1) * 64;
#pragma unroll
            for (int j = 0; j < 4; ++j) {
                if (j == 0 && !NO_EPI) {
                    if (c > 0) {
                        const LAS float* SCL = (const LAS float*)(lds + SCAL) + ((c - 1) & 1) * 1024;
                        const LAS float* RSp = (const LAS float*)(lds + RS); const LAS float* QNp = (const LAS float*)(lds + QN);
                        s16x4 vf[2][2];
                        { const unsigned vb = vfb + VSB + ((c - 1) & 1) * 8192;
                          asm volatile("ds_read_b64_tr_b16 %0, %4\n\tds_read_b64_tr_b16 %1, %4 offset:512\n\tds_read_b64_tr_b16 %2, %4 offset:4096\n\tds_read_b64_tr_b16 %3, %4 offset:4608"
                                       : "=&v"(vf[0][0]), "=&v"(vf[0][1]), "=&v"(vf[1][0]), "=&v"(vf[1][1]) : "v"(vb) : "memory"); }
#pragma unroll
                        for (int half = 0; half < 2; ++half) {
                            v2u ov[2], zv[2]; bf16x8 Bp[2][2]; float s_in[2], s_en[2], s_r0[2], s_r1[2], s_qn[2];
#pragma unroll
                            for (int u = 0; u < 2; ++u) { const int t = 16 * (2 * half + u) + x15; const int lo_ = t * 128 + (((2 * wave + (g4 >> 1)) ^ (t & 7)) << 4) + 8 * (g4 & 1);
                                ov[u] = *(const LAS v2u*)(lds + OT + lo_); zv[u] = *(const LAS v2u*)(lds + ZT + lo_);
#pragma unroll
                                for (int ks2 = 0; ks2 < 2; ++ks2) Bp[u][ks2] = *(const LAS bf16x8*)(lds + PS + t * 128 + (((4 * ks2 + g4) ^ (t & 7)) << 4));
                                s_in[u] = SCL[128 + t]; s_en[u] = SCL[256 + t]; s_r0[u] = RSp[t]; s_r1[u] = RSp[64 + t]; s_qn[u] = QNp[t]; }
                            asm volatile("s_waitcnt lgkmcnt(0)" : "+v"(vf[0][0]), "+v"(vf[0][1]), "+v"(vf[1][0]), "+v"(vf[1][1]) :: "memory");
                            __builtin_amdgcn_sched_barrier(0);
                            f32x4 Yi[2];
#pragma unroll
                            for (int u = 0; u < 2; ++u) { Yi[u] = (f32x4){0.f, 0.f, 0.f, 0.f};
#pragma unroll
                                for (int ks2 = 0; ks2 < 2; ++ks2) Yi[u] = MFMA16(cat8(vf[ks2][0], vf[ks2][1]), Bp[u][ks2], Yi[u]); }
#pragma unroll
                            for (int u = 0; u < 2; ++u) { const int tt = 2 * half + u, t = 16 * tt + x15;
                                const float inter = s_in[u];
                                const float den = s_r0[u] + s_r1[u] + inter * s_qn[u];
                                const float rden = __builtin_amdgcn_rcpf(fmaxf(fabsf(den), s_en[u]));
                                float hv[4]; float ssq = 0.f;
#pragma unroll
                                for (int r = 0; r < 4; ++r) { hv[r] = (Yi[u][r] + inter * Y[tt][r]) * rden; ssq += hv[r] * hv[r]; }
                                const float o0 = bf_lo(ov[u].x), o1 = bf_hi(ov[u].x), o2 = bf_lo(ov[u].y), o3 = bf_hi(ov[u].y);
                                const float z0 = bf_lo(zv[u].x), z1 = bf_hi(zv[u].x), z2 = bf_lo(zv[u].y), z3 = bf_hi(zv[u].y);
                                v2u w; w.x = pk2(hv[0] * fgate(o0, z0), hv[1] * fgate(o1, z1));
                                w.y = pk2(hv[2] * fgate(o2, z2), hv[3] * fgate(o3, z3));
                                *(LAS v2u*)(lds + ATILE + t * 128 + (((4 * wave + g4) ^ (t & 15)) << 3)) = w;
                                ssq = xsum32(xsum16(ssq));
                                if (g4 == 0) ((LAS float*)(lds + SSQ))[wave * 64 + t] = ssq;
                                Y[tt] = (f32x4){0.f, 0.f, 0.f, 0.f}; }
                        }
                    }
                    if (c < 64) {
                        const LAS float* SCL = (const LAS float*)(lds + SCAL) + (c & 1) * 1024;
                        s16x4 vf[2][2]; f32x4 wq[2][2];
                        { const unsigned vb = vfb + VSB + (c & 1) * 8192;
                          asm volatile("ds_read_b64_tr_b16 %0, %4\n\tds_read_b64_tr_b16 %1, %4 offset:512\n\tds_read_b64_tr_b16 %2, %4 offset:4096\n\tds_read_b64_tr_b16 %3, %4 offset:4608"
                                       : "=&v"(vf[0][0]), "=&v"(vf[0][1]), "=&v"(vf[1][0]), "=&v"(vf[1][1]) : "v"(vb) : "memory"); }
#pragma unroll
                        for (int ks2 = 0; ks2 < 2; ++ks2) { wq[ks2][0] = *(const LAS f32x4*)(SCL + 192 + 32 * ks2 + 8 * g4); wq[ks2][1] = *(const LAS f32x4*)(SCL + 192 + 32 * ks2 + 8 * g4 + 4); }
                        asm volatile("s_waitcnt lgkmcnt(0)" : "+v"(vf[0][0]), "+v"(vf[0][1]), "+v"(vf[1][0]), "+v"(vf[1][1]) :: "memory");
                        __builtin_amdgcn_sched_barrier(0);
#pragma unroll
                        for (int ks2 = 0; ks2 < 2; ++ks2) { const f32x4 w0 = wq[ks2][0], w1 = wq[ks2][1];
                            const v4u raw = __builtin_bit_cast(v4u, cat8(vf[ks2][0], vf[ks2][1])); v4u o;
                            o.x = pk2(bf_lo(raw.x) * w0[0], bf_hi(raw.x) * w0[1]); o.y = pk2(bf_lo(raw.y) * w0[2], bf_hi(raw.y) * w0[3]);
                            o.z = pk2(bf_lo(raw.z) * w1[0], bf_hi(raw.z) * w1[1]); o.w = pk2(bf_lo(raw.w) * w1[2], bf_hi(raw.w) * w1[3]);
                            Bw[ks2] = __builtin_bit_cast(bf16x8, o); }
                    }
                }
                if (j == 1 && c > 0) SC2_STORE_TILE(c - 1);
                if (c < 64 && !NO_C) {
                    const LAS unsigned char* QSL = lds + RING + slot * 32768; const unsigned ksl = lbase + RING + slot * 32768 + 16384;
                    const float decay = ((const LAS float*)(lds + SCAL))[(c & 1) * 1024 + 320];
#pragma unroll
                    for (int kb = 0; kb < 2; ++kb) {
                        s16x4 lo[2][4], hi[2][4];
                        { const unsigned qb_ = lbase + RING + slot * 32768 + (unsigned)(x15 * 256 + 8 * (g4 & 1));
#pragma unroll
                          for (int k2 = 0; k2 < 2; ++k2) { const int ks = 2 * kb + k2;
                            const unsigned bl_ = qb_ + (unsigned)(((4 * ks + (g4 >> 1)) ^ fx) << 4), bh_ = qb_ + (unsigned)(((4 * ks + 2 + (g4 >> 1)) ^ fx) << 4);
                            asm volatile("ds_read_b64 %0, %8\n\tds_read_b64 %1, %8 offset:4096\n\tds_read_b64 %2, %8 offset:8192\n\tds_read_b64 %3, %8 offset:12288\n\t"
                                         "ds_read_b64 %4, %9\n\tds_read_b64 %5, %9 offset:4096\n\tds_read_b64 %6, %9 offset:8192\n\tds_read_b64 %7, %9 offset:12288"
                                         : "=&v"(lo[k2][0]), "=&v"(lo[k2][1]), "=&v"(lo[k2][2]), "=&v"(lo[k2][3]), "=&v"(hi[k2][0]), "=&v"(hi[k2][1]), "=&v"(hi[k2][2]), "=&v"(hi[k2][3]) : "v"(bl_), "v"(bh_) : "memory"); } }
                        bf16x8 A[2];
#pragma unroll
                        for (int k2 = 0; k2 < 2; ++k2) { const int ks = 2 * kb + k2; const f32x4 c0 = C[8 * j + 2 * ks], c1 = C[8 * j + 2 * ks + 1];
                            v4u ap; ap.x = pk2(c0[0], c0[1]); ap.y = pk2(c0[2], c0[3]); ap.z = pk2(c1[0], c1[1]); ap.w = pk2(c1[2], c1[3]); A[k2] = __builtin_bit_cast(bf16x8, ap); }
                        asm volatile("s_waitcnt lgkmcnt(0)" : "+v"(lo[0][0]), "+v"(lo[0][1]), "+v"(lo[0][2]), "+v"(lo[0][3]), "+v"(hi[0][0]), "+v"(hi[0][1]), "+v"(hi[0][2]), "+v"(hi[0][3]),
                                     "+v"(lo[1][0]), "+v"(lo[1][1]), "+v"(lo[1][2]), "+v"(lo[1][3]), "+v"(hi[1][0]), "+v"(hi[1][1]), "+v"(hi[1][2]), "+v"(hi[1][3]) :: "memory");
                        __builtin_amdgcn_sched_barrier(0);
#pragma unroll
                        for (int k2 = 0; k2 < 2; ++k2)
#pragma unroll
                            for (int tt = 0; tt < 4; ++tt) Y[tt] = MFMA16(A[k2], cat8(lo[k2][tt], hi[k2][tt]), Y[tt]);
                        SC2_SB();
                    }
#pragma unroll
                    for (int dq = 0; dq < 2; ++dq) {
                        s16x4 ka[2][2][2][2];
#pragma unroll
                        for (int u = 0; u < 2; ++u) { const int dp = 2 * dq + u;
                            const unsigned b00 = ksl + ktrow[0] + (unsigned)(((ktbase[0]) ^ (2 * (2 * dp))) << 4), b01 = ksl + ktrow[1] + (unsigned)(((ktbase[1]) ^ (2 * (2 * dp))) << 4);
                            const unsigned b10 = ksl + ktrow[0] + (unsigned)(((ktbase[0]) ^ (2 * (2 * dp + 1))) << 4), b11 = ksl + ktrow[1] + (unsigned)(((ktbase[1]) ^ (2 * (2 * dp + 1))) << 4);
                            TR8N(ka[u][0][0][0], ka[u][0][0][1], ka[u][0][1][0], ka[u][0][1][1], ka[u][1][0][0], ka[u][1][0][1], ka[u][1][1][0], ka[u][1][1][1], b00, b01, b10, b11, 0, 8192); }
                        asm volatile("s_waitcnt lgkmcnt(0)" : "+v"(ka[0][0][0][0]), "+v"(ka[0][0][0][1]), "+v"(ka[0][0][1][0]), "+v"(ka[0][0][1][1]), "+v"(ka[0][1][0][0]), "+v"(ka[0][1][0][1]), "+v"(ka[0][1][1][0]), "+v"(ka[0][1][1][1]),
                                     "+v"(ka[1][0][0][0]), "+v"(ka[1][0][0][1]), "+v"(ka[1][0][1][0]), "+v"(ka[1][0][1][1]), "+v"(ka[1][1][0][0]), "+v"(ka[1][1][0][1]), "+v"(ka[1][1][1][0]), "+v"(ka[1][1][1][1]) :: "memory");
                        __builtin_amdgcn_sched_barrier(0);
#pragma unroll
                        for (int u = 0; u < 2; ++u)
#pragma unroll
                            for (int d2 = 0; d2 < 2; ++d2) { const int T = 8 * j + 2 * (2 * dq + u) + d2; f32x4 cc = C[T] * decay;
#pragma unroll
                                for (int ks2 = 0; ks2 < 2; ++ks2) cc = MFMA16(cat8(ka[u][d2][0][ks2], ka[u][d2][1][ks2]), Bw[ks2], cc);
                                C[T] = cc; }
                    }
                }
                asm volatile("s_waitcnt lgkmcnt(0)" ::: "memory");
                SC2_BAR();
                slot = (slot == 2) ? 0 : slot + 1;
                if (c == 64) break;
            }
        }
        SC2_STORE_TILE(63);
        { int ln2 = lane; asm volatile("" : "+v"(ln2)); const int xo = ln2 & 15, go = ln2 >> 4;
          float* cp = out + O_CP + ((size_t)(b * NH + h) * DH + 4 * go) * DH + es * 64 + e0 + xo;
#pragma unroll
        for (int T = 0; T < 32; ++T)
#pragma unroll
            for (int r = 0; r < 4; ++r) { if (!DRY) cp[(size_t)(16 * T + r) * DH] = C[T][r]; else asm volatile("" :: "v"(C[T][r])); } }
    } else {
        const int sw = wave - 4;
        const int tt = (sw == 0) ? 0 : 1, st = (sw == 2) ? 1 : 0;
        f32x16 Racc; bf16x8 Bwn[2];
#pragma unroll
        for (int r = 0; r < 16; ++r) Racc[r] = 0.f;
        Bwn[0] = Bwn[1] = (bf16x8){0, 0, 0, 0, 0, 0, 0, 0};
        unsigned srcq[4]; unsigned srcv[2]; unsigned srco[2];
        { const int x15 = lane & 15, g4 = lane >> 4;
#pragma unroll
        for (int i = 0; i < 4; ++i) { const int row = 4 * (4 * sw + i) + g4; srcq[i] = (unsigned)(row * 128 + 8 * (x15 ^ fsw(row & 15))); }
#pragma unroll
        for (int i = 0; i < 2; ++i) { const int row = 8 * (2 * sw + i) + (lane >> 3); srco[i] = (unsigned)(row * 64 + 8 * ((lane & 7) ^ (row & 7))); }
#pragma unroll
        for (int i = 0; i < 2; ++i) srcv[i] = (unsigned)(512 * (2 * sw + i) + 8 * lane);
        }
#define SC2_GLDS(src, dstoff) __builtin_amdgcn_global_load_lds((const unsigned*)(src), (LAS unsigned*)(lds + (dstoff)), 16, 0, 0)
#define SC2_ISSUE_SLAB(gidx, slt) do { const int g_ = (gidx) < 255 ? (gidx) : 255; const bf16* qb = P1 + ((size_t)g_ * 32 + qpair) * 16384; const bf16* kb = qb + 8192; \
        _Pragma("unroll") for (int i_ = 0; i_ < 4; ++i_) { SC2_GLDS(qb + srcq[i_], RING + (slt) * 32768 + 1024 * (4 * sw + i_)); SC2_GLDS(kb + srcq[i_], RING + (slt) * 32768 + 16384 + 1024 * (4 * sw + i_)); } } while (0)
#define SC2_ISSUE_VS(cidx) do { const int c_ = (cidx) < 63 ? (cidx) : 63; const bf16* vb_ = P1 + P1_V + (((size_t)c_ * 32 + (b * 4 + h)) * 8 + es) * 4096; \
        _Pragma("unroll") for (int i_ = 0; i_ < 2; ++i_) SC2_GLDS(vb_ + srcv[i_], VSB + ((cidx) & 1) * 8192 + 1024 * (2 * sw + i_)); \
        SC2_GLDS(SCG + (size_t)c_ * 1024 + 256 * sw + 4 * lane, SCAL + ((cidx) & 1) * 4096 + 1024 * sw); } while (0)
#define SC2_ISSUE_OZ(cidx) do { const bf16* ob_ = P1 + P1_V + P1_PART + (((size_t)(cidx) * 32 + (b * 4 + h)) * 8 + es) * 4096; \
        _Pragma("unroll") for (int i_ = 0; i_ < 2; ++i_) { SC2_GLDS(ob_ + srco[i_], OT + 1024 * (2 * sw + i_)); SC2_GLDS(ob_ + P1_PART + srco[i_], ZT + 1024 * (2 * sw + i_)); } } while (0)
        SC2_ISSUE_VS(0);
        SC2_ISSUE_SLAB(0, 0);
        SC2_ISSUE_SLAB(1, 1);
        asm volatile("s_waitcnt vmcnt(8) lgkmcnt(0)" ::: "memory");
        SC2_BAR();
        int slot = 0;
        for (int c = 0; c <= 64; ++c) {
            SC2_GEOM();
            const LAS float* SCL = (const LAS float*)(lds + SCAL) + (c & 1) * 1024;
#pragma unroll
            for (int j = 0; j < 4; ++j) {
                if (c < 64) {
                    const int s2 = (slot == 0) ? 2 : slot - 1;
                    if (!NO_LOAD) { SC2_ISSUE_SLAB(4 * c + j + 2, s2);
                    if (j == 1) SC2_ISSUE_VS(c + 1);
                    if (j == 2) SC2_ISSUE_OZ(c); }
                    const LAS unsigned char* QSL = lds + RING + slot * 32768; const LAS unsigned char* KSL = QSL + 16384;
                    if (!NO_S) {
                    if (sw < 3) {
                        const int ra = 32 * st + r31, rb = 32 * tt + r31;
                        { bf16x8 Af[8], Bf[8];
#pragma unroll
                            for (int ks = 0; ks < 8; ++ks) { Af[ks] = *(const LAS bf16x8*)(KSL + ra * 256 + (((2 * ks + hh) ^ fx) << 4)); Bf[ks] = *(const LAS bf16x8*)(QSL + rb * 256 + (((2 * ks + hh) ^ fx) << 4)); }
                            SC2_W();
#pragma unroll
                            for (int ks = 0; ks < 8; ++ks) Racc = MFMA32(Af[ks], Bf[ks], Racc);
                            SC2_SB(); }
                    } else {
                        f32x4 qa[4];
#pragma unroll
                        for (int t16 = 0; t16 < 4; ++t16) qa[t16] = (f32x4){Racc[4 * t16], Racc[4 * t16 + 1], Racc[4 * t16 + 2], Racc[4 * t16 + 3]};
                        { bf16x8 Bn[4], Aq[4][4];
#pragma unroll
                            for (int ks = 0; ks < 4; ++ks) { Bn[ks] = *(const LAS bf16x8*)(lds + NBF + (c & 1) * 1024 + (128 * j + 32 * ks + 8 * g4) * 2);
#pragma unroll
                                for (int t16 = 0; t16 < 4; ++t16) Aq[ks][t16] = *(const LAS bf16x8*)(QSL + (16 * t16 + x15) * 256 + (((4 * ks + g4) ^ fx) << 4)); }
                            SC2_W();
#pragma unroll
                            for (int ks = 0; ks < 4; ++ks) { if (x15 != 0) Bn[ks] = (bf16x8){0, 0, 0, 0, 0, 0, 0, 0};
#pragma unroll
                                for (int t16 = 0; t16 < 4; ++t16) qa[t16] = MFMA16(Aq[ks][t16], Bn[ks], qa[t16]); }
                            SC2_SB(); }
#pragma unroll
                        for (int t16 = 0; t16 < 4; ++t16) { Racc[4 * t16] = qa[t16][0]; Racc[4 * t16 + 1] = qa[t16][1]; Racc[4 * t16 + 2] = qa[t16][2]; Racc[4 * t16 + 3] = qa[t16][3]; }
                    }
#ifndef SC2_OLDN
                    { const unsigned ksl = lbase + RING + slot * 32768 + 16384;
                      s16x4 ka[2][2][2]; f32x4 wq[2][2]; f32x4 nvo[2];
                      LAS float* NV0 = (LAS float*)(lds + NVEC) + 128 * j + 32 * sw + 4 * g4;
                      const unsigned b00 = ksl + ktrow[0] + (unsigned)(((ktbase[0]) ^ (2 * (2 * sw))) << 4), b01 = ksl + ktrow[1] + (unsigned)(((ktbase[1]) ^ (2 * (2 * sw))) << 4);
                      const unsigned b10 = ksl + ktrow[0] + (unsigned)(((ktbase[0]) ^ (2 * (2 * sw + 1))) << 4), b11 = ksl + ktrow[1] + (unsigned)(((ktbase[1]) ^ (2 * (2 * sw + 1))) << 4);
                      TR8N(ka[0][0][0], ka[0][0][1], ka[0][1][0], ka[0][1][1], ka[1][0][0], ka[1][0][1], ka[1][1][0], ka[1][1][1], b00, b01, b10, b11, 0, 8192);
                      if (j == 0) {
#pragma unroll
                          for (int ks2 = 0; ks2 < 2; ++ks2) { wq[ks2][0] = *(const LAS f32x4*)(SCL + 192 + 32 * ks2 + 8 * g4); wq[ks2][1] = *(const LAS f32x4*)(SCL + 192 + 32 * ks2 + 8 * g4 + 4); } }
                      nvo[0] = *(const LAS f32x4*)NV0; nvo[1] = *(const LAS f32x4*)(NV0 + 16);
                      const float decay = SCL[320];
                      WAIT8(ka[0][0][0], ka[0][0][1], ka[0][1][0], ka[0][1][1], ka[1][0][0], ka[1][0][1], ka[1][1][0], ka[1][1][1]);
                      if (j == 0) {
#pragma unroll
                          for (int ks2 = 0; ks2 < 2; ++ks2) { const f32x4 w0 = wq[ks2][0], w1 = wq[ks2][1];
                              v4u o = (v4u){pk2(w0[0], w0[1]), pk2(w0[2], w0[3]), pk2(w1[0], w1[1]), pk2(w1[2], w1[3])}; if (x15 != 0) o = (v4u){0u, 0u, 0u, 0u}; Bwn[ks2] = __builtin_bit_cast(bf16x8, o); } }
#pragma unroll
                      for (int d2 = 0; d2 < 2; ++d2) { f32x4 nn = (f32x4){0.f, 0.f, 0.f, 0.f};
#pragma unroll
                          for (int ks2 = 0; ks2 < 2; ++ks2) nn = MFMA16(cat8(ka[d2][0][ks2], ka[d2][1][ks2]), Bwn[ks2], nn);
                          if (x15 == 0) { const int d = 128 * j + 32 * sw + 16 * d2 + 4 * g4; const f32x4 nv = nvo[d2] * decay + nn; *(LAS f32x4*)(NV0 + 16 * d2) = nv;
                              v2u w; w.x = pk2(nv[0], nv[1]); w.y = pk2(nv[2], nv[3]); *(LAS v2u*)(lds + NBF + ((c + 1) & 1) * 1024 + d * 2) = w; } }
                    }
#else
                    { const int dq = ln_ >> 3, sp = ln_ & 7; const int chunk = 4 * sw + (dq >> 1); float a0 = 0.f, a1 = 0.f, a2 = 0.f, a3 = 0.f;
#pragma unroll
                        for (int ss = 0; ss < 8; ++ss) { const int s = 8 * sp + ss; const v2u kv = *(const LAS v2u*)(KSL + s * 256 + ((chunk ^ fsw(s & 15)) << 4) + 8 * (dq & 1)); const float w = SCL[192 + s];
                            a0 += w * bf_lo(kv.x); a1 += w * bf_hi(kv.x); a2 += w * bf_lo(kv.y); a3 += w * bf_hi(kv.y); }
#pragma unroll
                        for (int o = 1; o < 8; o <<= 1) { a0 += __shfl_xor(a0, o); a1 += __shfl_xor(a1, o); a2 += __shfl_xor(a2, o); a3 += __shfl_xor(a3, o); }
                        if (sp == 0) { const int d = 128 * j + 32 * sw + 4 * dq; LAS float* NV = (LAS float*)(lds + NVEC) + d; f32x4 nv = *(LAS f32x4*)NV; nv = nv * SCL[320] + (f32x4){a0, a1, a2, a3}; *(LAS f32x4*)NV = nv;
                            v2u w; w.x = pk2(nv[0], nv[1]); w.y = pk2(nv[2], nv[3]); *(LAS v2u*)(lds + NBF + ((c + 1) & 1) * 1024 + d * 2) = w; } }
#endif
                    if (j == 3) {
                        if (sw < 3) {
                            const int t = 32 * tt + r31; const float At = SCL[t]; float rsum = 0.f;
                            f32x4 Bs[4];
#pragma unroll
                            for (int g = 0; g < 4; ++g) Bs[g] = *(const LAS f32x4*)(SCL + 64 + 32 * st + 8 * g + 4 * hh);
                            SC2_W();
#pragma unroll
                            for (int g = 0; g < 4; ++g) { float pv[4];
#pragma unroll
                                for (int jj = 0; jj < 4; ++jj) { const int s = 32 * st + 8 * g + 4 * hh + jj; const float ev = __builtin_amdgcn_exp2f((At - Bs[g][jj]) * 1.4426950408889634f);
                                    const float dm = (s <= t) ? ev : 0.f; pv[jj] = Racc[4 * g + jj] * dm; rsum += pv[jj]; }
                                v2u w; w.x = pk2(pv[0], pv[1]); w.y = pk2(pv[2], pv[3]);
                                *(LAS v2u*)(lds + PS + t * 128 + (((4 * st + g) ^ (t & 7)) << 4) + 8 * hh) = w; }
                            rsum = xsum32(rsum);
                            if (hh == 0) ((LAS float*)(lds + RS))[st * 64 + t] = rsum;
                        } else if (x15 == 0) {
#pragma unroll
                            for (int t16 = 0; t16 < 4; ++t16)
#pragma unroll
                                for (int r = 0; r < 4; ++r) ((LAS float*)(lds + QN))[16 * t16 + 4 * g4 + r] = Racc[4 * t16 + r];
                        }
#pragma unroll
                        for (int r = 0; r < 16; ++r) Racc[r] = 0.f;
                    }
                    }
                }
                if (c < 64) { if (j == 1) asm volatile("s_waitcnt vmcnt(11) lgkmcnt(0)" ::: "memory"); else if (j == 2) asm volatile("s_waitcnt vmcnt(12) lgkmcnt(0)" ::: "memory"); else asm volatile("s_waitcnt vmcnt(8) lgkmcnt(0)" ::: "memory"); }
                else asm volatile("s_waitcnt vmcnt(0) lgkmcnt(0)" ::: "memory");
                SC2_BAR();
                slot = (slot == 2) ? 0 : slot + 1;
                if (c == 64) break;
            }
        }
    }
    __syncthreads();
    { const int tid2 = (wv << 6) | lane_id();
      if (!DRY && es == 0) { out[O_NP + (size_t)(b * NH + h) * DH + tid2] = ((const LAS float*)(lds + NVEC))[tid2]; if (tid2 == 0) out[O_MP + b * NH + h] = *(const LAS float*)(lds + LEND); } }
    __syncthreads();
}
}

namespace sscan {
constexpr int QT = 0;
constexpr int KT = 16384;
constexpr int V8 = 32768;
constexpr int SM_ = 34816;
constexpr int SCV = 35072;
constexpr int RED = 36864;
constexpr int N0 = 53248;
DI void sample_item(const Params& P, LAS unsigned char* lds, int item, int wv) {
    int tid_ = (wv << 6) | lane_id(); asm volatile("" : "+v"(tid_)); const int tid = tid_, lane = tid & 63, wave = __builtin_amdgcn_readfirstlane(tid >> 6);
    const int es = item & 7, h = (item >> 3) & 3, b = item >> 5;
    unsigned char* ws = P.ws; float* out = P.out;
    const bf16* P1 = (const bf16*)(ws + WS_P1); const float* GATES = (const float*)(ws + WS_GATES);
    bf16* A3 = (bf16*)(ws + WS_A3); float* HSS = (float*)(ws + WS_HSS);
    const size_t row0 = (size_t)TP + b * 8;
    const bf16* P1S = P1 + P1_S + (size_t)(b * 8) * NP1;
    const float* C0 = P.in[2] + (size_t)(b * NH + h) * DH * DH; const float* n0 = P.in[3] + (size_t)(b * NH + h) * DH; const float m0 = P.in[4][b * NH + h];
    LAS float* qT = (LAS float*)(lds + QT); LAS float* kT = (LAS float*)(lds + KT); LAS float* v8 = (LAS float*)(lds + V8);
    LAS float* Sm = (LAS float*)(lds + SM_); LAS float* scv = (LAS float*)(lds + SCV); LAS float* red = (LAS float*)(lds + RED); LAS float* nn = (LAS float*)(lds + N0);
    const int dg = tid >> 4, e4 = tid & 15;
    f32x4 cin[16];
#pragma unroll
    for (int dd = 0; dd < 16; ++dd) cin[dd] = *(const f32x4*)(C0 + (size_t)(dg * 16 + dd) * DH + es * 64 + 4 * e4);
    __syncthreads();
    float bcum[8], mt[8], ig[8]; float run = 0.f;
#pragma unroll
    for (int t = 0; t < 8; ++t) { const float* gp = GATES + (row0 + t) * 8; ig[t] = gp[h]; run += gp[4 + h]; bcum[t] = run; }
#pragma unroll
    for (int t = 0; t < 8; ++t) { float mx = bcum[t] + m0;
#pragma unroll
        for (int s = 0; s < 8; ++s) if (s <= t) mx = fmaxf(mx, bcum[t] - bcum[s] + ig[s]);
        mt[t] = mx; }
    const float mnew = mt[7]; const float decay = __expf(bcum[7] + m0 - mnew);
    float wsv[8];
#pragma unroll
    for (int s = 0; s < 8; ++s) wsv[s] = __expf(bcum[7] - bcum[s] + ig[s] - mnew);
    { const int d = tid;
#pragma unroll
        for (int t = 0; t < 8; ++t) { const float qv = bf_lo((unsigned)P1S[(size_t)t * NP1 + h * 512 + d]); const float kv = bf_lo((unsigned)P1S[(size_t)t * NP1 + 2048 + h * 512 + d]);
            qT[d * 8 + t] = qv; kT[d * 8 + t] = kv; }
        nn[d] = n0[d];
        const int t = tid >> 6, e = tid & 63; v8[t * 64 + e] = bf_lo((unsigned)P1S[(size_t)t * NP1 + 4096 + h * 512 + es * 64 + e]); }
    __syncthreads();
    { const int t = wave; float acc[9];
#pragma unroll
        for (int s = 0; s < 9; ++s) acc[s] = 0.f;
#pragma unroll
        for (int i = 0; i < 8; ++i) { const int d = lane + 64 * i; const float qv = qT[d * 8 + t];
#pragma unroll
            for (int s = 0; s < 8; ++s) acc[s] += qv * kT[d * 8 + s];
            acc[8] += qv * nn[d]; }
#pragma unroll
        for (int s = 0; s < 9; ++s) acc[s] = wave_sum(acc[s]);
        if (lane < 8) { float val = 0.f;
#pragma unroll
            for (int s = 0; s < 8; ++s) val = (lane == s) ? acc[s] : val;
            const int s = lane; float bt = 0.f, bs = 0.f, igs = 0.f, mtt = 0.f;
#pragma unroll
            for (int u = 0; u < 8; ++u) { bt = (u == t) ? bcum[u] : bt; mtt = (u == t) ? mt[u] : mtt; bs = (u == s) ? bcum[u] : bs; igs = (u == s) ? ig[u] : igs; }
            Sm[t * 8 + s] = (s <= t) ? val * __expf(bt - bs + igs - mtt) : 0.f;
            if (lane == 0) { scv[t] = __expf(bt + m0 - mtt); scv[8 + t] = __expf(-mtt); scv[16 + t] = acc[8]; } }
    }
    __syncthreads();
    { const int d = tid;
#pragma unroll
        for (int s = 0; s < 8; ++s) kT[d * 8 + s] *= wsv[s]; }
    __syncthreads();
    f32x4 acc[8];
#pragma unroll
    for (int t = 0; t < 8; ++t) acc[t] = (f32x4){0.f, 0.f, 0.f, 0.f};
    f32x4 vv[8];
#pragma unroll
    for (int s = 0; s < 8; ++s) vv[s] = *(const LAS f32x4*)(v8 + s * 64 + 4 * e4);
    float* Cout = out + O_CS + (size_t)(b * NH + h) * DH * DH;
#pragma unroll
    for (int dd = 0; dd < 16; ++dd) { const int d = dg * 16 + dd;
        const f32x4 c = cin[dd];
        const f32x4 q0 = *(const LAS f32x4*)(qT + d * 8), q1 = *(const LAS f32x4*)(qT + d * 8 + 4);
        const f32x4 k0 = *(const LAS f32x4*)(kT + d * 8), k1 = *(const LAS f32x4*)(kT + d * 8 + 4);
        acc[0] += c * q0[0]; acc[1] += c * q0[1]; acc[2] += c * q0[2]; acc[3] += c * q0[3]; acc[4] += c * q1[0]; acc[5] += c * q1[1]; acc[6] += c * q1[2]; acc[7] += c * q1[3];
        f32x4 cn = c * decay;
        cn += vv[0] * k0[0]; cn += vv[1] * k0[1]; cn += vv[2] * k0[2]; cn += vv[3] * k0[3]; cn += vv[4] * k1[0]; cn += vv[5] * k1[1]; cn += vv[6] * k1[2]; cn += vv[7] * k1[3];
        *(f32x4*)(Cout + (size_t)d * DH + es * 64 + 4 * e4) = cn; }
#pragma unroll
    for (int t = 0; t < 8; ++t)
#pragma unroll
        for (int j = 0; j < 4; ++j) { acc[t][j] = xsum32(xsum16(acc[t][j])); }
    if (lane < 16) {
#pragma unroll
        for (int t = 0; t < 8; ++t) *(LAS f32x4*)(red + (wave * 8 + t) * 64 + 4 * e4) = acc[t]; }
    __syncthreads();
    { const int t = tid >> 6, e = tid & 63;
        float yin = 0.f;
#pragma unroll
        for (int w = 0; w < 8; ++w) yin += red[(w * 8 + t) * 64 + e];
        float num = 0.f, den = 0.f;
#pragma unroll
        for (int s = 0; s < 8; ++s) { const float sv = Sm[t * 8 + s]; num += sv * v8[s * 64 + e]; den += sv; }
        const float inter = scv[t]; num += inter * yin; den += inter * scv[16 + t];
        const float hv = num / fmaxf(fabsf(den), scv[8 + t]);
        const size_t row = row0 + t;
        const float ov = bf_lo((unsigned)P1S[(size_t)t * NP1 + 6144 + h * 512 + es * 64 + e]), zv = bf_lo((unsigned)P1S[(size_t)t * NP1 + 8192 + h * 512 + es * 64 + e]);
        A3[row * DI_ + h * 512 + es * 64 + e] = (bf16)f2bf(hv * fgate(ov, zv));
        const float ssq = wave_sum(hv * hv);
        if (lane == 0) HSS[row * 32 + h * 8 + es] = ssq;
    }
    if (es == 0) { const int d = tid; float a = nn[d] * decay;
#pragma unroll
        for (int s = 0; s < 8; ++s) a += kT[d * 8 + s];
        out[O_NS + (size_t)(b * NH + h) * DH + d] = a; if (tid == 0) out[O_MS + b * NH + h] = mnew; }
}
}

DI int t5_bucket(int dist) {
    if (dist < 16) return dist;
    const float d = (float)dist;
    const int large = 16 + (int)(logf(d / 16.0f) / 4.852030263919617f * 16.0f);
    return large < 31 ? large : 31;
}
namespace attn {
constexpr int KS = 0, VS = 32768, BIAS = 65536;
constexpr int NITEMS = BATCH * NQH * 32;
struct ItemGeo { int head, b, dil, rcl, nb; size_t rowb; };
DI ItemGeo item_geo(int item) {
    ItemGeo g; const int cb = item & 31; g.head = (item >> 5) % NQH; g.b = item / (32 * NQH);
    const int grp = g.head >> 3; g.dil = grp == 0 ? 1 : (grp == 1 ? 4 : 16); const int nbk = 32 / g.dil;
    g.rcl = cb / nbk; g.nb = cb % nbk; g.rowb = (size_t)g.b * SEQ; return g;
}
struct ItemRegs { v4u k[2], v[2]; bf16x8 q[2]; float bias; };
constexpr int KBLK = 32768;
constexpr int ABIAS = 3 * KBLK;
DI void blk_load(v4u (&k)[2], v4u (&v)[2], const Params& P, const ItemGeo& g, int blk, int tid) {
    const bf16* KVQZ = (const bf16*)(P.ws + WS_KVQZ);
#pragma unroll
    for (int i = 0; i < 2; ++i) { const int L = i * NTHR + tid, kj = L >> 3, ch = L & 7; const size_t row = g.rowb + (size_t)(blk * 128 + kj) * g.dil + g.rcl;
        k[i] = *(const v4u*)(KVQZ + row * N2 + g.head * 64 + ch * 8); v[i] = *(const v4u*)(KVQZ + row * N2 + QW + g.head * 64 + ch * 8); }
}
DI void blk_store(const v4u (&k)[2], const v4u (&v)[2], LAS unsigned char* slot, int tid) {
#pragma unroll
    for (int i = 0; i < 2; ++i) { const int L = i * NTHR + tid, kj = L >> 3, ch = L & 7;
        *(LAS v4u*)(slot + kj * 128 + ((ch ^ (kj & 7)) << 4)) = k[i]; *(LAS v4u*)(slot + 16384 + kj * 128 + ((ch ^ (2 * ((kj >> 1) & 3))) << 4)) = v[i]; }
}
DI void item_load(ItemRegs& R, const Params& P, const ItemGeo& g, int tid, int wave, int x15, int G4) {
    const bf16* KVQZ = (const bf16*)(P.ws + WS_KVQZ);
    blk_load(R.k, R.v, P, g, g.nb, tid);
    const int qi = 16 * wave + x15; const size_t qrow = g.rowb + (size_t)(g.nb * 128 + qi) * g.dil + g.rcl;
#pragma unroll
    for (int ks = 0; ks < 2; ++ks) R.q[ks] = *(const bf16x8*)(KVQZ + qrow * N2 + 2 * QW + g.head * 64 + 32 * ks + 8 * G4);
    { const int rel = 159 - tid; R.bias = (tid < 192 && rel >= 0 && rel <= 128) ? P.in[19][t5_bucket(rel * g.dil) * NQH + g.head] : -INFINITY; }
}
DI void prompt_phase(const Params& P, LAS unsigned char* lds, int vcu, int G, int wv) {
    int tid_ = (wv << 6) | lane_id(); asm volatile("" : "+v"(tid_)); const int tid = tid_, lane = tid & 63, wave = __builtin_amdgcn_readfirstlane(tid >> 6);
    const int x15 = lane & 15, G4 = lane >> 4;
    unsigned char* ws = P.ws;
    bf16* OG = (bf16*)(ws + WS_OG); float* LSE = (float*)(ws + WS_LSE);
    const int per = (NITEMS + G - 1) / G; int item = vcu * per; const int iend = (item + per < NITEMS) ? item + per : NITEMS;
    if (item >= iend) return;
    __syncthreads();
    ItemRegs R; ItemGeo g = item_geo(item);
    int sl = 1;
    {
        v4u pk[2], pv[2];
        if (g.nb > 0) blk_load(pk, pv, P, g, g.nb - 1, tid); else { pk[0] = pk[1] = pv[0] = pv[1] = (v4u){0u, 0u, 0u, 0u}; }
        item_load(R, P, g, tid, wave, x15, G4);
        blk_store(pk, pv, lds + 0 * KBLK, tid);
        blk_store(R.k, R.v, lds + 1 * KBLK, tid);
        if (tid < 192) ((LAS float*)(lds + ABIAS))[tid] = R.bias; }
    bf16x8 qf[2] = {R.q[0], R.q[1]};
    __syncthreads();
    int par = 0;
    for (;;) {
        const int nxt = item + 1; const bool has_next = nxt < iend;
        ItemGeo gn = g;
        if (has_next) { gn = item_geo(nxt); item_load(R, P, gn, tid, wave, x15, G4); }
        const int slp = (sl == 0) ? 2 : sl - 1, sln = (sl == 2) ? 0 : sl + 1;
        const LAS unsigned char* CB = lds + sl * KBLK; const LAS unsigned char* PB = lds + slp * KBLK;
        const int nb = g.nb, dil = g.dil, head = g.head;
        const int qi = 16 * wave + x15; const size_t qrow = g.rowb + (size_t)(nb * 128 + qi) * dil + g.rcl;
        const int base = wave & ~1;
        f32x4 S[10];
        { bf16x8 Af[10][2];
#pragma unroll
          for (int kt = 0; kt < 10; ++kt) { const int T = base + kt; const LAS unsigned char* kb = (T < 8) ? PB : CB; const int key = 16 * (T & 7) + x15;
#pragma unroll
              for (int ks = 0; ks < 2; ++ks) Af[kt][ks] = *(const LAS bf16x8*)(kb + key * 128 + (((4 * ks + G4) ^ (key & 7)) << 4)); }
          SC2_W();
#pragma unroll
          for (int kt = 0; kt < 10; ++kt) { S[kt] = (f32x4){0.f, 0.f, 0.f, 0.f};
#pragma unroll
              for (int ks = 0; ks < 2; ++ks) S[kt] = MFMA16(Af[kt][ks], qf[ks], S[kt]); }
          SC2_SB(); }
        const int i16 = lane & 15, q4 = i16 >> 2, p4 = i16 & 3;
        float bl[10][4]; s16x4 vlo[5][4], vhi[5][4];
        { const LAS float* BL = (const LAS float*)(lds + ABIAS + par * 768) + (4 * G4 - x15 - 16 * (wave - base) + 31);
#pragma unroll
          for (int kt = 0; kt < 10; ++kt)
#pragma unroll
              for (int r = 0; r < 4; ++r) bl[kt][r] = BL[16 * kt + r];
#pragma unroll
          for (int kp = 0; kp < 5; ++kp) {
              const int T0 = base + 2 * kp;
              const int keyr = 16 * (T0 & 7) + 4 * G4 + q4; const int mm = (keyr >> 1) & 3;
              const unsigned vb = (unsigned)(uintptr_t)((T0 < 8) ? PB : CB) + 16384u + (unsigned)(keyr * 128 + 8 * p4);
              const unsigned v0 = vb + (unsigned)((0 ^ mm) << 5), v1 = vb + (unsigned)((1 ^ mm) << 5), v2 = vb + (unsigned)((2 ^ mm) << 5), v3 = vb + (unsigned)((3 ^ mm) << 5);
              asm volatile("ds_read_b64_tr_b16 %0, %8\n\tds_read_b64_tr_b16 %1, %9\n\tds_read_b64_tr_b16 %2, %10\n\tds_read_b64_tr_b16 %3, %11\n\t"
                           "ds_read_b64_tr_b16 %4, %8 offset:2048\n\tds_read_b64_tr_b16 %5, %9 offset:2048\n\tds_read_b64_tr_b16 %6, %10 offset:2048\n\tds_read_b64_tr_b16 %7, %11 offset:2048"
                           : "=&v"(vlo[kp][0]), "=&v"(vlo[kp][1]), "=&v"(vlo[kp][2]), "=&v"(vlo[kp][3]), "=&v"(vhi[kp][0]), "=&v"(vhi[kp][1]), "=&v"(vhi[kp][2]), "=&v"(vhi[kp][3]) : "v"(v0), "v"(v1), "v"(v2), "v"(v3) : "memory"); }
          SC2_W(); }
        float mx = -INFINITY;
#pragma unroll
        for (int kt = 0; kt < 10; ++kt) { const bool dead = (nb == 0) && (base + kt < 8);
#pragma unroll
            for (int r = 0; r < 4; ++r) { const float sl_ = S[kt][r] * 0.125f + bl[kt][r]; const float sv = dead ? -INFINITY : sl_; S[kt][r] = sv; mx = fmaxf(mx, sv); } }
        mx = xmax32(xmax16(mx));
        float sum = 0.f;
#pragma unroll
        for (int kt = 0; kt < 10; ++kt)
#pragma unroll
            for (int r = 0; r < 4; ++r) { const float pe = __builtin_amdgcn_exp2f((S[kt][r] - mx) * 1.4426950408889634f); S[kt][r] = pe; sum += pe; }
        sum = xsum32(xsum16(sum));
        const float rinv = __builtin_amdgcn_rcpf(sum);
        f32x4 O[4];
#pragma unroll
        for (int dt = 0; dt < 4; ++dt) O[dt] = (f32x4){0.f, 0.f, 0.f, 0.f};
#pragma unroll
        for (int kp = 0; kp < 5; ++kp) {
            v4u pb; pb.x = pk2(S[2 * kp][0], S[2 * kp][1]); pb.y = pk2(S[2 * kp][2], S[2 * kp][3]); pb.z = pk2(S[2 * kp + 1][0], S[2 * kp + 1][1]); pb.w = pk2(S[2 * kp + 1][2], S[2 * kp + 1][3]);
            const bf16x8 Bp = __builtin_bit_cast(bf16x8, pb);
#pragma unroll
            for (int dt = 0; dt < 4; ++dt) O[dt] = MFMA16(scan::cat8(vlo[kp][dt], vhi[kp][dt]), Bp, O[dt]);
        }
        bf16* op = OG + qrow * QW + head * 64;
#pragma unroll
        for (int dt = 0; dt < 4; ++dt) { v2u w; w.x = pk2(O[dt][0] * rinv, O[dt][1] * rinv); w.y = pk2(O[dt][2] * rinv, O[dt][3] * rinv); *(v2u*)(op + 16 * dt + 4 * G4) = w; }
        if (G4 == 0) LSE[qrow * NQH + head] = mx + __logf(sum);
        if (!has_next) break;
        blk_store(R.k, R.v, lds + sln * KBLK, tid);
        if (tid < 192) ((LAS float*)(lds + ABIAS + (par ^ 1) * 768))[tid] = R.bias;
        qf[0] = R.q[0]; qf[1] = R.q[1];
        item = nxt; g = gn; par ^= 1; sl = sln;
        __syncthreads();
    }
    __syncthreads();
}

DI void sample_item(const Params& P, int item, int lane) {
    const int head = item % NQH, s = (item / NQH) & 7, b = item / (NQH * 8);
    const int grp = head >> 3, hs = head & 7; const int dil = grp == 0 ? 1 : (grp == 1 ? 4 : 16); const int L = grp == 0 ? 128 : (grp == 1 ? 512 : 2048);
    const float* buf = P.in[5 + grp] + (size_t)b * L * 1024;
    unsigned char* ws = P.ws;
    const bf16* KVQZ = (const bf16*)(ws + WS_KVQZ); bf16* OG = (bf16*)(ws + WS_OG); float* LSE = (float*)(ws + WS_LSE);
    const size_t row = (size_t)TP + b * 8 + s;
    const int kq = lane >> 4, dl = lane & 15;
    f32x4 q; { const v2u qv = *(const v2u*)(KVQZ + row * N2 + 2 * QW + head * 64 + 4 * dl); q = (f32x4){bf_lo(qv.x), bf_hi(qv.x), bf_lo(qv.y), bf_hi(qv.y)}; }
    float m = -INFINITY, l = 0.f; f32x4 acc = (f32x4){0.f, 0.f, 0.f, 0.f};
    for (int j0 = 0; j0 < 132; j0 += 16) {
        f32x4 kv[4], vv[4]; bool ok[4]; float bia[4];
#pragma unroll
        for (int u = 0; u < 4; ++u) { const int j = j0 + 4 * u + kq; ok[u] = j <= 128; kv[u] = (f32x4){0.f, 0.f, 0.f, 0.f}; vv[u] = kv[u]; bia[u] = 0.f;
            if (ok[u]) { const int idx = L + s - dil * j; bia[u] = P.in[19][t5_bucket(dil * j) * NQH + head];
                if (idx >= L) { const size_t r2 = (size_t)TP + b * 8 + (idx - L);
                    const v2u ku = *(const v2u*)(KVQZ + r2 * N2 + head * 64 + 4 * dl), vu = *(const v2u*)(KVQZ + r2 * N2 + QW + head * 64 + 4 * dl);
                    kv[u] = (f32x4){bf_lo(ku.x), bf_hi(ku.x), bf_lo(ku.y), bf_hi(ku.y)}; vv[u] = (f32x4){bf_lo(vu.x), bf_hi(vu.x), bf_lo(vu.y), bf_hi(vu.y)}; }
                else { const float* rp = buf + (size_t)idx * 1024 + hs * 64 + 4 * dl; kv[u] = *(const f32x4*)rp; vv[u] = *(const f32x4*)(rp + 512); } } }
#pragma unroll
        for (int u = 0; u < 4; ++u) {
            float d = (q[0] * kv[u][0] + q[1] * kv[u][1]) + (q[2] * kv[u][2] + q[3] * kv[u][3]);
            d += __shfl_xor(d, 1); d += __shfl_xor(d, 2); d += __shfl_xor(d, 4); d += __shfl_xor(d, 8);
            if (ok[u]) { const float sc = d * 0.125f + bia[u];
                const float mn = fmaxf(m, sc); const float al = __expf(m - mn), p = __expf(sc - mn);
                l = l * al + p; acc = acc * al + vv[u] * p; m = mn; } }
    }
#pragma unroll
    for (int o = 16; o < 64; o <<= 1) { const float m2 = __shfl_xor(m, o), l2 = __shfl_xor(l, o); f32x4 a2; a2[0] = __shfl_xor(acc[0], o); a2[1] = __shfl_xor(acc[1], o); a2[2] = __shfl_xor(acc[2], o); a2[3] = __shfl_xor(acc[3], o);
        const float mn = fmaxf(m, m2); const float f1 = __expf(m - mn), f2 = __expf(m2 - mn); l = l * f1 + l2 * f2; acc = acc * f1 + a2 * f2; m = mn; }
    if (kq == 0) { const float ri = 1.0f / l; v2u w; w.x = pk2(acc[0] * ri, acc[1] * ri); w.y = pk2(acc[2] * ri, acc[3] * ri); *(v2u*)(OG + row * QW + head * 64 + 4 * dl) = w;
        if (dl == 0) LSE[row * NQH + head] = m + __logf(l); }
}
}

DI void merge_phase(const Params& P, int vcu, int G, int wv) {
    int tid_ = (wv << 6) | lane_id(); asm volatile("" : "+v"(tid_));
    unsigned char* ws = P.ws;
    const bf16* KVQZ = (const bf16*)(ws + WS_KVQZ); const bf16* OG = (const bf16*)(ws + WS_OG); const float* LSE = (const float*)(ws + WS_LSE); bf16* A5 = (bf16*)(ws + WS_A5);
    const size_t total = (size_t)M * 64;
    for (size_t i = (size_t)vcu * NTHR + tid_; i < total; i += (size_t)G * NTHR) {
        const size_t row = i >> 6; const int hs = (int)(i & 63) >> 3, d8 = (int)(i & 7) * 8;
        const float l0 = LSE[row * NQH + hs], l1 = LSE[row * NQH + 8 + hs], l2 = LSE[row * NQH + 16 + hs];
        const float mx = fmaxf(l0, fmaxf(l1, l2)); float w0 = __expf(l0 - mx), w1 = __expf(l1 - mx), w2 = __expf(l2 - mx); const float ri = 1.0f / (w0 + w1 + w2); w0 *= ri; w1 *= ri; w2 *= ri;
        const v4u a = *(const v4u*)(OG + row * QW + hs * 64 + d8), bq = *(const v4u*)(OG + row * QW + 512 + hs * 64 + d8), cq = *(const v4u*)(OG + row * QW + 1024 + hs * 64 + d8);
        const v4u z = *(const v4u*)(KVQZ + row * N2 + 3 * QW + hs * 64 + d8);
        v4u o;
#define MRG(f) { const float zl = bf_lo(z.f), zh = bf_hi(z.f); \
        const float vl = (w0 * bf_lo(a.f) + w1 * bf_lo(bq.f) + w2 * bf_lo(cq.f)) * zl * fsigmoid(zl); \
        const float vh = (w0 * bf_hi(a.f) + w1 * bf_hi(bq.f) + w2 * bf_hi(cq.f)) * zh * fsigmoid(zh); o.f = pk2(vl, vh); }
        MRG(x) MRG(y) MRG(z) MRG(w)
#undef MRG
        *(v4u*)(A5 + row * AOUT + hs * 64 + d8) = o;
    }
}

#ifndef REP_P0
#define REP_P0 1
#endif
#ifndef REP_G1
#define REP_G1 1
#endif
#ifndef REP_SCAN
#define REP_SCAN 1
#endif
#ifndef REP_SSCAN
#define REP_SSCAN 1
#endif
#ifndef REP_G3
#define REP_G3 1
#endif
#ifndef REP_G4
#define REP_G4 1
#endif
#ifndef REP_ATT
#define REP_ATT 1
#endif
#ifndef REP_SATT
#define REP_SATT 1
#endif
#ifndef REP_MERGE
#define REP_MERGE 1
#endif

constexpr int SG_LD = 68, SG_PW = 64 * SG_LD;
template <class F> DI void sgemm_tile(LAS unsigned char* lds, const bf16* A, int K, const bf16* Wt, int mt, int nt, int wv, const F& f) {
    const int lane = lane_id(), tid = (wv << 6) | lane, r = lane & 15, g = lane >> 4;
    const int kw = K >> 3, k0w = wv * kw;
    f32x4 acc[4][4];
#pragma unroll
    for (int m = 0; m < 4; ++m)
#pragma unroll
        for (int n = 0; n < 4; ++n) acc[m][n] = (f32x4){0.f, 0.f, 0.f, 0.f};
    const bf16* ap = A + (size_t)(64 * mt + r) * K + k0w + 8 * g; const bf16* bp = Wt + (size_t)(64 * nt + r) * K + k0w + 8 * g;
    for (int ks = 0; ks < (kw >> 5); ++ks) {
        bf16x8 a[4], b[4];
#pragma unroll
        for (int m = 0; m < 4; ++m) { a[m] = *(const bf16x8*)(ap + (size_t)(16 * m) * K + 32 * ks); b[m] = *(const bf16x8*)(bp + (size_t)(16 * m) * K + 32 * ks); }
#pragma unroll
        for (int m = 0; m < 4; ++m)
#pragma unroll
            for (int n = 0; n < 4; ++n) acc[m][n] = MFMA16(a[m], b[n], acc[m][n]);
    }
    __syncthreads();
    LAS float* Pw = (LAS float*)lds + wv * SG_PW;
#pragma unroll
    for (int m = 0; m < 4; ++m)
#pragma unroll
        for (int n = 0; n < 4; ++n)
#pragma unroll
            for (int i = 0; i < 4; ++i) Pw[(16 * m + 4 * g + i) * SG_LD + 16 * n + r] = acc[m][n][i];
    __syncthreads();
    f(tid >> 3, 8 * (tid & 7), (const LAS float*)lds);
    __syncthreads();
}
__global__ void __launch_bounds__(NTHR, 2) yoco_fwd(Params P) {
    extern __shared__ __attribute__((aligned(16))) unsigned char lds_raw[];
    LAS unsigned char* lds = (LAS unsigned char*)lds_raw;
    cg::grid_group grid = cg::this_grid();
    const int G = gridDim.x, bx = blockIdx.x;
    const int wv = __builtin_amdgcn_readfirstlane(threadIdx.x >> 6);
    unsigned char* ws = P.ws;
    int vcu, vrr;
    {
        LAS int* sh = (LAS int*)(lds + LDS_BYTES - 16);
        if (threadIdx.x == 0) {
            unsigned* cnt = (unsigned*)(ws + WS_CTL);
            const unsigned xcc = (unsigned)__builtin_amdgcn_s_getreg((3 << 11) | 20) & 7u;
            const unsigned t = __hip_atomic_fetch_add(cnt + 64 * xcc, 1u, __ATOMIC_RELAXED, __HIP_MEMORY_SCOPE_AGENT);
            unsigned c[8]; unsigned sum = 0; unsigned spins = 0;
            for (;;) { sum = 0;
#pragma unroll
                for (int j = 0; j < 8; ++j) { c[j] = __hip_atomic_load(cnt + 64 * j, __ATOMIC_RELAXED, __HIP_MEMORY_SCOPE_AGENT); sum += c[j]; }
                if (sum == (unsigned)G || ++spins > (1u << 20)) break;
                __builtin_amdgcn_s_sleep(1); }
            bool bal = (sum == (unsigned)G) && (G % 8 == 0);
#pragma unroll
            for (int j = 0; j < 8; ++j) bal = bal && (c[j] == (unsigned)(G / 8));
            if (bal) { sh[0] = (int)(xcc * (unsigned)(G / 8) + t); sh[1] = (int)(t * 8 + xcc); }
            else { sh[0] = (G % 8 == 0) ? (bx % 8) * (G / 8) + bx / 8 : bx; sh[1] = bx; }
        }
        __syncthreads();
        vcu = __builtin_amdgcn_readfirstlane(sh[0]); vrr = __builtin_amdgcn_readfirstlane(sh[1]);
        __syncthreads();
    }
    volatile LAS unsigned* bst = (volatile LAS unsigned*)(lds + LDS_BYTES - 32);
    if (threadIdx.x < 2) bst[threadIdx.x] = 0u;
    __syncthreads();
    XcdBarrier xbar = xcd_barrier_post((unsigned*)(ws + WS_CTL + 16384), bst);
#define GSYNC() xcd_barrier(xbar)

#ifndef NO_P0
    for (int rep_ = 0; rep_ < REP_P0; ++rep_) { p0_phase(P, lds, vcu, G, wv); }
#endif
    if (gridDim.x == 0x7fffffffu) grid.sync();
    GSYNC();
    { pg8::Gemm g{(const bf16*)(ws + WS_XN), (const bf16*)(ws + WS_WA), M, NP1, D}; pg8::StaticOrder S; S.init(M, NP1, G, vrr);
      pg8::EpiP1 E{(bf16*)(ws + WS_P1), NP1};
#ifndef NO_G1
      for (int rep_ = 0; rep_ < REP_G1; ++rep_) { pg8::gemm_phase<pg8::EpiP1, true, true>(lds, g, S, E, wv); }
#endif
 }
    GSYNC();
#ifndef NO_SCAN
    for (int rep_ = 0; rep_ < REP_SCAN; ++rep_) { for (int it = vrr; it < BATCH * NH * 8; it += G) scan2::prompt_scan<0>(P, lds, it, wv); }
#ifdef PROBE_MODE
    for (int it = vrr; it < BATCH * NH * 8; it += G) scan2::prompt_scan<PROBE_MODE>(P, lds, it, wv);
#endif
#endif
#ifndef NO_SSCAN
    for (int rep_ = 0; rep_ < REP_SSCAN; ++rep_) { for (int it = vcu; it < DECB * NH * 8; it += G) sscan::sample_item(P, lds, it, wv); }
#endif
    GSYNC();
    for (int it = vcu; it < 64; it += G) { const int mt = it >> 4, nt = it & 15;
        const float* hss = (const float*)(ws + WS_HSS); const float* xs = P.in[1]; float* outp = P.out + O_Y; bf16* xb = (bf16*)(ws + WS_XN); float* ss1 = (float*)(ws + WS_SS1);
        auto f3 = [&](int row, int c8, const LAS float* Pp) { const int srow = 64 * mt + row; const size_t grow = (size_t)TP + srow; float fh[4];
#pragma unroll
            for (int h = 0; h < 4; ++h) { const f32x4 a = *(const f32x4*)(hss + grow * 32 + h * 8), b2 = *(const f32x4*)(hss + grow * 32 + h * 8 + 4);
                fh[h] = __builtin_amdgcn_rsqf(((a[0] + a[1]) + (a[2] + a[3]) + (b2[0] + b2[1]) + (b2[2] + b2[3])) * (1.0f / 512.0f) + EPS); }
            f32x4 s0 = (f32x4){0.f, 0.f, 0.f, 0.f}, s1 = s0;
#pragma unroll
            for (int w = 0; w < 8; ++w) { const LAS float* q = Pp + w * SG_PW + row * SG_LD + c8; s0 += *(const LAS f32x4*)q * fh[w >> 1]; s1 += *(const LAS f32x4*)(q + 4) * fh[w >> 1]; }
            const size_t o = (size_t)srow * D + 64 * nt + c8; const f32x4 x0 = *(const f32x4*)(xs + o) + s0, x1 = *(const f32x4*)(xs + o + 4) + s1;
            v4u wq; wq.x = pk2(x0[0], x0[1]); wq.y = pk2(x0[2], x0[3]); wq.z = pk2(x1[0], x1[1]); wq.w = pk2(x1[2], x1[3]); *(v4u*)(xb + grow * D + 64 * nt + c8) = wq;
            float ssq = (x0[0] * x0[0] + x0[1] * x0[1]) + (x0[2] * x0[2] + x0[3] * x0[3]) + (x1[0] * x1[0] + x1[1] * x1[1]) + (x1[2] * x1[2] + x1[3] * x1[3]);
            ssq += __shfl_xor(ssq, 1); ssq += __shfl_xor(ssq, 2); ssq += __shfl_xor(ssq, 4);
            if (c8 == 0) ss1[grow * 16 + nt] = ssq; };
        sgemm_tile(lds, (const bf16*)(ws + WS_A3) + (size_t)TP * DI_, DI_, (const bf16*)(ws + WS_WOA), mt, nt, wv, f3); }
    { pg8::Gemm g{(const bf16*)(ws + WS_A3), (const bf16*)(ws + WS_WOA), TP, D, DI_}; pg8::StaticOrder S; S.init(TP, D, G, vrr);
      pg8::EpiG3 E{(const float*)(ws + WS_HSS), (const bf16*)(ws + WS_XN), (const float*)(ws + WS_RNORM), P.out + O_Y, (bf16*)(ws + WS_XN), (float*)(ws + WS_SS1)};
#ifndef NO_G3
      for (int rep_ = 0; rep_ < REP_G3; ++rep_) { pg8::gemm_phase<pg8::EpiG3, true, true>(lds, g, S, E, wv); }
#endif
 }
    GSYNC();
    { pg8::Gemm g{(const bf16*)(ws + WS_XN), (const bf16*)(ws + WS_W2), M, N2, D}; pg8::StaticOrder S; S.init(M, N2, G, vrr);
      pg8::EpiG4 E{(const float*)(ws + WS_SS1), P.in[15], P.in[18], (bf16*)(ws + WS_KVQZ), P.out};
#ifndef NO_G4
      for (int rep_ = 0; rep_ < REP_G4; ++rep_) { pg8::gemm_phase<pg8::EpiG4, true, true>(lds, g, S, E, wv); }
#endif
 }
    GSYNC();
#ifndef NO_ATT
    for (int rep_ = 0; rep_ < REP_ATT; ++rep_) { attn::prompt_phase(P, lds, vcu, G, wv); }
#endif
    { const int wave = wv;
#ifndef NO_SATT
      for (int rep_ = 0; rep_ < REP_SATT; ++rep_) { for (int it = vcu * 8 + wave; it < TS * NQH; it += G * 8) attn::sample_item(P, it, lane_id()); }
#endif
 }
    GSYNC();
#ifndef NO_MERGE
    for (int rep_ = 0; rep_ < REP_MERGE; ++rep_) { merge_phase(P, vcu, G, wv); }
#endif
    GSYNC();
    for (int it = vcu; it < 64; it += G) { const int mt = it >> 4, nt = it & 15; float* outp = P.out + O_Y;
        auto f5 = [&](int row, int c8, const LAS float* Pp) { const size_t grow = (size_t)TP + 64 * mt + row; f32x4 s0 = (f32x4){0.f, 0.f, 0.f, 0.f}, s1 = s0;
#pragma unroll
            for (int w = 0; w < 8; ++w) { const LAS float* q = Pp + w * SG_PW + row * SG_LD + c8; s0 += *(const LAS f32x4*)q; s1 += *(const LAS f32x4*)(q + 4); }
            const v4u xq = *(const v4u*)((const bf16*)(ws + WS_XN) + grow * D + 64 * nt + c8); float* o = outp + grow * D + 64 * nt + c8;
            *(f32x4*)o = (f32x4){bf_lo(xq.x), bf_hi(xq.x), bf_lo(xq.y), bf_hi(xq.y)} + s0; *(f32x4*)(o + 4) = (f32x4){bf_lo(xq.z), bf_hi(xq.z), bf_lo(xq.w), bf_hi(xq.w)} + s1; };
        sgemm_tile(lds, (const bf16*)(ws + WS_A5) + (size_t)TP * AOUT, AOUT, (const bf16*)(ws + WS_WOB), mt, nt, wv, f5); }
    { pg8::Gemm g{(const bf16*)(ws + WS_A5), (const bf16*)(ws + WS_WOB), TP, D, AOUT}; pg8::StaticOrder S; S.init(TP, D, G, vrr);
      pg8::EpiG5 E{P.out + O_Y, (const bf16*)(ws + WS_XN)};
#ifndef NO_G5
      pg8::gemm_phase<pg8::EpiG5, true, true>(lds, g, S, E, wv);
#endif
 }
}

extern "C" void kernel_launch(void* const* d_in, const int* in_sizes, int n_in, void* d_out, int out_size, void* d_ws, size_t ws_size, hipStream_t stream) {
    static int grid = 0;
    if (grid == 0) {
        if (n_in != 21 || (size_t)out_size != O_END || ws_size < WS_NEED) { fprintf(stderr, "kernel_launch: unexpected sizes n_in %d out %d (want %zu) ws %zu (want %zu)\n", n_in, out_size, (size_t)O_END, ws_size, (size_t)WS_NEED); grid = -1; return; }
        int dev = 0, cus = 0, per_cu = 0;
        (void)hipGetDevice(&dev); (void)hipDeviceGetAttribute(&cus, hipDeviceAttributeMultiprocessorCount, dev);
        if (hipFuncSetAttribute((const void*)yoco_fwd, hipFuncAttributeMaxDynamicSharedMemorySize, LDS_BYTES) != hipSuccess) { fprintf(stderr, "kernel_launch: hipFuncSetAttribute failed\n"); grid = -1; return; }
        if (hipOccupancyMaxActiveBlocksPerMultiprocessor(&per_cu, (const void*)yoco_fwd, NTHR, LDS_BYTES) != hipSuccess || per_cu < 1) { fprintf(stderr, "kernel_launch: occupancy query says %d\n", per_cu); per_cu = 1; }
        (void)hipGetLastError();
        grid = cus * 1;
        fprintf(stderr, "kernel_launch: cus %d per_cu %d grid %d\n", cus, per_cu, grid);
    }
    if (grid < 0) return;
    (void)hipMemsetAsync((char*)d_ws + WS_CTL, 0, 65536, stream);
    Params p{};
    for (int i = 0; i < 21; ++i) p.in[i] = (const float*)d_in[i];
    p.out = (float*)d_out; p.ws = (unsigned char*)d_ws;
    void* args[] = {&p};
    hipError_t e = hipLaunchCooperativeKernel((const void*)yoco_fwd, dim3(grid), dim3(NTHR), args, LDS_BYTES, stream);
    if (e != hipSuccess) fprintf(stderr, "cooperative launch failed: %s (grid %d)\n", hipGetErrorString(e), grid);
}
```

Before: 1.946 ms.

## Split phases across CU subsets, relayout K/V/Q per head, add nontemporal memory ops

Several changes land together. The grid barrier is simplified, and new split arrive/wait and counter barriers let a subset of workgroups run the sample-group GEMMs (P1 and G4) while the others do weight prep or prompt attention. The G4 epilogue now writes K, V and Q transposed into per-head, dilation-permuted contiguous buffers, so attention block loads become contiguous. Many loads and stores become nontemporal, and the barrier spin sleep is lengthened. This adds scheduling complexity and fixed hand-tuned splits that only apply when the grid has 256 workgroups.

```diff
diff --git a/kernel.hip b/kernel.hip
--- a/kernel.hip
+++ b/kernel.hip
@@ -81,6 +81,8 @@
 constexpr size_t WS_A5 = 680 * MiB;
 constexpr size_t WS_SCALG = 901 * MiB;
 constexpr size_t WS_NEED = 984 * MiB;
+constexpr size_t WS_KP = 713 * MiB, WS_VP = WS_KP + 96 * MiB;
+constexpr size_t WS_QP = 127 * MiB;
 
 constexpr size_t P1_V = (size_t)TP * 4096, P1_PART = (size_t)TP * 2048, P1_S = P1_V + 3 * P1_PART;
 constexpr int LDS_BYTES = 163840;
@@ -102,17 +104,19 @@
 __device__ __forceinline__ unsigned xb_ld(unsigned* p)              { return __hip_atomic_load(p, __ATOMIC_RELAXED, __HIP_MEMORY_SCOPE_AGENT); }
 __device__ __forceinline__ unsigned xb_add(unsigned* p, unsigned v) { return __hip_atomic_fetch_add(p, v, __ATOMIC_RELAXED, __HIP_MEMORY_SCOPE_AGENT); }
 __device__ __forceinline__ unsigned xb_xcc_id() { return (unsigned)__builtin_amdgcn_s_getreg((3 << 11) | 20) & 0xFu; }
-#define XB_SPIN(cond, bar) do { unsigned _sp = 0; while (cond) { __builtin_amdgcn_s_sleep(1); \
+#define XB_SPIN(cond, bar) do { unsigned _sp = 0; while (cond) { __builtin_amdgcn_s_sleep(3); \
     if ((++_sp & 255u) == 0u) { if (xb_ld(&(bar)[XB_TMO])) break; if (_sp > XB_SPIN_CAP) { atomicAdd(&(bar)[XB_TMO], 1u); break; } } } } while (0)
 
 struct XcdBarrier {
     unsigned* bar; unsigned x;
+    int wv;
     volatile LAS unsigned* st;
 };
 
-__device__ __forceinline__ XcdBarrier xcd_barrier_post(unsigned* bar, volatile LAS unsigned* st) {
-    XcdBarrier b; b.bar = bar; b.x = xb_xcc_id(); b.st = st;
-    if (threadIdx.x == 0) (void)xb_add(&bar[XB_XCNT(b.x)], 1u);
+#define XB_T0(b) ((b).wv == 0 && lane_id() == 0)
+__device__ __forceinline__ XcdBarrier xcd_barrier_post(unsigned* bar, volatile LAS unsigned* st, int wv) {
+    XcdBarrier b; b.bar = bar; b.x = xb_xcc_id(); b.st = st; b.wv = wv;
+    if (XB_T0(b)) (void)xb_add(&bar[XB_XCNT(b.x)], 1u);
     return b;
 }
 __device__ __forceinline__ void xcd_barrier_complete(unsigned* bar, unsigned x, unsigned& nloc, unsigned& nx) {
@@ -132,7 +136,7 @@
 __device__ __forceinline__ void xcd_barrier(const XcdBarrier& b) {
     asm volatile("s_waitcnt vmcnt(0)" ::: "memory");
     __syncthreads();
-    if (threadIdx.x == 0) {
+    if (XB_T0(b)) {
         unsigned* bar = b.bar;
         __builtin_amdgcn_s_waitcnt(0);
         unsigned nloc = b.st[0], nx = b.st[1];
@@ -143,18 +147,48 @@
             __builtin_amdgcn_fence(__ATOMIC_RELEASE, "agent");
             asm volatile("s_waitcnt vmcnt(0)" ::: "memory");
             const unsigned og = xb_add(&bar[XB_TOP], 1u);
-            const unsigned tg = og / nx;
-            if (og + 1u == (tg + 1u) * nx) xb_add(&bar[XB_TOPGEN], 1u);
-            else XB_SPIN(xb_ld(&bar[XB_TOPGEN]) == tg, bar);
+            if (og + 1u != (gen + 1u) * nx) XB_SPIN(xb_ld(&bar[XB_TOP]) < (gen + 1u) * nx, bar);
             __builtin_amdgcn_fence(__ATOMIC_ACQUIRE, "agent");
-            xb_add(&bar[XB_XGEN(b.x)], 1u);
             asm volatile("s_waitcnt vmcnt(0)" ::: "memory");
         } else {
-            XB_SPIN(xb_ld(&bar[XB_XGEN(b.x)]) == gen, bar);
+            XB_SPIN(xb_ld(&bar[XB_TOP]) < (gen + 1u) * nx, bar);
             __builtin_amdgcn_fence(__ATOMIC_ACQUIRE, "agent");
             asm volatile("s_waitcnt vmcnt(0)" ::: "memory");
         }
     }
+    __syncthreads();
+}
+
+#define XB2_XSUB(s, j) (4096 + 2048 * (s) + 64 * (j))
+#define XB2_TOP(s)     (4096 + 2048 * (s) + 1024)
+#define XB2_CNT(s)     (4096 + 2048 * (s) + 1088)
+__device__ __forceinline__ void xcd_arrive(const XcdBarrier& b, int s) {
+    asm volatile("s_waitcnt vmcnt(0)" ::: "memory");
+    __syncthreads();
+    if (XB_T0(b)) {
+        unsigned* bar = b.bar; __builtin_amdgcn_s_waitcnt(0);
+        unsigned nloc = b.st[0];
+        if (nloc == 0u) { unsigned nx; xcd_barrier_complete(bar, b.x, nloc, nx); b.st[0] = nloc; b.st[1] = nx; }
+        const unsigned old = xb_add(&bar[XB2_XSUB(s, b.x)], 1u);
+        if (old + 1u == nloc) { __builtin_amdgcn_fence(__ATOMIC_RELEASE, "agent"); asm volatile("s_waitcnt vmcnt(0)" ::: "memory"); xb_add(&bar[XB2_TOP(s)], 1u); }
+    }
+}
+__device__ __forceinline__ void xcd_wait(const XcdBarrier& b, int s) {
+    if (XB_T0(b)) {
+        unsigned* bar = b.bar; const unsigned nx = b.st[1];
+        XB_SPIN(xb_ld(&bar[XB2_TOP(s)]) < nx, bar);
+        __builtin_amdgcn_fence(__ATOMIC_ACQUIRE, "agent"); asm volatile("s_waitcnt vmcnt(0)" ::: "memory");
+    }
+    __syncthreads();
+}
+__device__ __forceinline__ void cnt_signal(const XcdBarrier& b, int s) {
+    asm volatile("s_waitcnt vmcnt(0)" ::: "memory");
+    __syncthreads();
+    if (XB_T0(b)) { __builtin_amdgcn_s_waitcnt(0); __builtin_amdgcn_fence(__ATOMIC_RELEASE, "agent"); asm volatile("s_waitcnt vmcnt(0)" ::: "memory"); xb_add(&b.bar[XB2_CNT(s)], 1u); }
+}
+__device__ __forceinline__ void cnt_wait(const XcdBarrier& b, int s, unsigned target) {
+    if (XB_T0(b)) { unsigned* bar = b.bar; XB_SPIN(xb_ld(&bar[XB2_CNT(s)]) < target, bar);
+        __builtin_amdgcn_fence(__ATOMIC_ACQUIRE, "agent"); asm volatile("s_waitcnt vmcnt(0)" ::: "memory"); }
     __syncthreads();
 }
 
@@ -311,7 +345,7 @@
 }
 struct EpiP1 {
     static constexpr bool PERM = true, HAS_PREP = false, RESCALE = false;
-    bf16* O; int ldc;
+    bf16* O; int ldc; int rbase;
     DI void prep(const Unit&, int, LAS unsigned char*, int) const {}
     DI void rescale(f32x4 (&)[2][2][4][2], int, int, LAS unsigned char*, int, int) const {}
     DI void operator()(const f32x4 (&acc)[2][2][4][2], const Unit& u, int, LAS unsigned char* lds, int wr, int wc, int fr, int fq) const {
@@ -328,12 +362,12 @@
                 p1.x = cvt_pk_bf16(b0[0], b0[1]); p1.y = cvt_pk_bf16(b0[2], b0[3]); p1.z = cvt_pk_bf16(b1[0], b1[1]); p1.w = cvt_pk_bf16(b1[2], b1[3]);
                 v4u o[2]; wave_xpose(scr, fr, fq, 4 + fq, p0, p1, lane, o[0], o[1]);
 #pragma unroll
-                for (int h = 0; h < 2; ++h) { const int row = u.pm * BM + ai * HALF + wr * 64 + m * 16 + rr + 8 * h; size_t off;
+                for (int h = 0; h < 2; ++h) { const int row = rbase + u.pm * BM + ai * HALF + wr * 64 + m * 16 + rr + 8 * h; size_t off;
                     if (row >= TP) off = P1_S + (size_t)(row - TP) * NP1 + col;
                     else { const int b = row >> 12, c = (row >> 6) & 63, t = row & 63;
                         if (part < 2) off = ((((size_t)(4 * c + (d >> 7)) * 32 + (b * 4 + hh)) * 2) + part) * 8192 + t * 128 + (d & 127);
                         else off = P1_V + (size_t)(part - 2) * P1_PART + (((size_t)c * 32 + (b * 4 + hh)) * 8 + (d >> 6)) * 4096 + t * 64 + (d & 63); }
-                    *(v4u*)(O + off) = o[h]; } }
+                    __builtin_nontemporal_store(o[h], (v4u*)(O + off)); } }
     }
 };
 
@@ -409,10 +443,12 @@
     const float* ss1;
     const float* kgain; const float* qgain;
     bf16* O;
+    unsigned char* wsb;
     float* out;
+    int rbase;
     DI void prep(const Unit& u, int ui, LAS unsigned char* lds, int tid) const {
         LAS float* T = (LAS float*)(lds + XTAB + (ui & 1) * 4096);
-        if (tid < 256) { const float* p = ss1 + (size_t)(u.pm * BM + tid) * 16; float s = 0.f;
+        if (tid < 256) { const float* p = ss1 + (size_t)(rbase + u.pm * BM + tid) * 16; float s = 0.f;
 #pragma unroll
             for (int j = 0; j < 4; ++j) { const f32x4 v = *(const f32x4*)(p + j * 4); s += (v[0] + v[1]) + (v[2] + v[3]); }
             T[tid] = __builtin_amdgcn_rsqf(s * (1.0f / 1024.0f) + EPS); }
@@ -421,6 +457,8 @@
     DI void rescale(f32x4 (&)[2][2][4][2], int, int, LAS unsigned char*, int, int) const {}
     DI void operator()(const f32x4 (&acc)[2][2][4][2], const Unit& u, int ui, LAS unsigned char* lds, int wr, int wc, int fr, int fq) const {
         const LAS float* T = (const LAS float*)(lds + XTAB + (ui & 1) * 4096);
+        const int lane = fr + 16 * fq, wid = wr * 4 + wc, rr = lane >> 3, cc = lane & 7;
+        LAS unsigned char* scr = lds + XSCR + wid * 2048;
         const int pn = u.pn; const int kind = pn < 6 ? 0 : (pn < 12 ? 1 : (pn < 18 ? 2 : 3));
         const bool normed = (kind == 0 || kind == 2);
         const float* gp = (kind == 0) ? kgain : qgain;
@@ -430,6 +468,8 @@
 #pragma unroll
             for (int n = 0; n < 2; ++n) gv[bj][n] = normed ? *(const f32x4*)(gp + 32 * bj + 8 * fq + 4 * n) : (f32x4){1.f, 1.f, 1.f, 1.f};
         const int lcol = pn * BM + 64 * wc + 8 * fq;
+        const int hq = (kind < 3) ? (pn - 6 * kind) * 4 + wc : 0; const int lgd = hq < 8 ? 0 : (hq < 16 ? 2 : 4);
+        const size_t kvoff = (kind == 0) ? WS_KP : ((kind == 1) ? WS_VP : WS_QP); bf16* kvqp = (bf16*)(wsb + kvoff);
         const int head = (kind < 2) ? ((pn - 6 * kind) * 4 + wc) : 0;
         const int grp = head >> 3, hs = head & 7;
         const int wrows = grp == 0 ? 128 : (grp == 1 ? 512 : 2048);
@@ -438,7 +478,7 @@
 #pragma unroll
         for (int ai = 0; ai < 2; ++ai)
 #pragma unroll
-            for (int m = 0; m < 4; ++m) { const int rl = ai * HALF + wr * 64 + m * 16 + fr; const int row = u.pm * BM + rl; const float rs = T[rl];
+            for (int m = 0; m < 4; ++m) { const int rl = ai * HALF + wr * 64 + m * 16 + fr; const int row = rbase + u.pm * BM + rl; const float rs = T[rl];
                 f32x4 x[2][2]; float ssq = 0.f;
 #pragma unroll
                 for (int bj = 0; bj < 2; ++bj)
@@ -449,10 +489,17 @@
                     for (int bj = 0; bj < 2; ++bj)
 #pragma unroll
                         for (int n = 0; n < 2; ++n) x[bj][n] = x[bj][n] * hr * gv[bj][n]; }
-                bf16* rowp = O + (size_t)row * N2 + lcol;
-#pragma unroll
-                for (int bj = 0; bj < 2; ++bj) { v4u w; w.x = cvt_pk_bf16(x[bj][0][0], x[bj][0][1]); w.y = cvt_pk_bf16(x[bj][0][2], x[bj][0][3]); w.z = cvt_pk_bf16(x[bj][1][0], x[bj][1][1]); w.w = cvt_pk_bf16(x[bj][1][2], x[bj][1][3]);
-                    *(v4u*)(rowp + 32 * bj) = w; }
+                {
+                  v4u wq[2];
+#pragma unroll
+                  for (int bj = 0; bj < 2; ++bj) { wq[bj].x = cvt_pk_bf16(x[bj][0][0], x[bj][0][1]); wq[bj].y = cvt_pk_bf16(x[bj][0][2], x[bj][0][3]); wq[bj].z = cvt_pk_bf16(x[bj][1][0], x[bj][1][1]); wq[bj].w = cvt_pk_bf16(x[bj][1][2], x[bj][1][3]); }
+                  v4u o2[2]; wave_xpose(scr, fr, fq, 4 + fq, wq[0], wq[1], lane, o2[0], o2[1]);
+#pragma unroll
+                  for (int h2 = 0; h2 < 2; ++h2) { const int row2 = rbase + u.pm * BM + ai * HALF + wr * 64 + m * 16 + rr + 8 * h2;
+                      bf16* rowp = O + (size_t)row2 * N2 + pn * BM + 64 * wc + 8 * cc;
+                      if (kind < 3 && row2 < TP) { const int b = row2 >> 12, t = row2 & 4095;
+                          rowp = kvqp + ((size_t)((b * NQH + hq) << 12) + (size_t)(((t & ((1 << lgd) - 1)) << (12 - lgd)) | (t >> lgd))) * 64 + 8 * cc; }
+                      __builtin_nontemporal_store(o2[h2], (v4u*)rowp); } }
                 if (kind < 2) {
                     float* dst = nullptr;
                     if (row >= TP) dst = out + obase_s + (size_t)(row - TP) * 1024 + kind * 512 + hs * 64;
@@ -494,7 +541,7 @@
                 wave_xpose(scr, fr, fq, 4 + fq, __builtin_bit_cast(v4u, acc[ai][bj][m][0]), __builtin_bit_cast(v4u, acc[ai][bj][m][1]), lane, o0, o1);
 #pragma unroll
                 for (int h = 0; h < 2; ++h) { const v2u xq = xv[gi & 1][bj][h]; const f32x4 x1 = (f32x4){bf_lo(xq.x), bf_hi(xq.x), bf_lo(xq.y), bf_hi(xq.y)};
-                    *(f32x4*)(out + xoff(ai, m, bj, h)) = x1 + __builtin_bit_cast(f32x4, h ? o1 : o0); } }
+                    __builtin_nontemporal_store(x1 + __builtin_bit_cast(f32x4, h ? o1 : o0), (f32x4*)(out + xoff(ai, m, bj, h))); } }
         }
     }
 };
@@ -504,7 +551,7 @@
     const int k0 = 64 * kb;
     f32x4 wv_[8];
 #pragma unroll
-    for (int i = 0; i < 8; ++i) wv_[i] = *(const f32x4*)(W + (size_t)(k0 + 8 * i + (lane >> 3)) * ldw + ncol0 + 4 * (lane & 7));
+    for (int i = 0; i < 8; ++i) wv_[i] = __builtin_nontemporal_load((const f32x4*)(W + (size_t)(k0 + 8 * i + (lane >> 3)) * ldw + ncol0 + 4 * (lane & 7)));
 #pragma unroll
     for (int i = 0; i < 8; ++i) { const int kk = 8 * i + (lane >> 3); const float gsc = (gain ? gain[k0 + kk] : 1.0f) * cscale; LAS float* d = scr + kk * 33 + 4 * (lane & 7);
         d[0] = wv_[i][0] * gsc; d[1] = wv_[i][1] * gsc; d[2] = wv_[i][2] * gsc; d[3] = wv_[i][3] * gsc; }
@@ -517,17 +564,19 @@
     LDS_WAIT(); asm volatile("" ::: "memory");
 }
 
-DI void p0_phase(const Params& P, LAS unsigned char* lds, int vcu, int G, int wv) {
+DI void p0_phase(const Params& P, LAS unsigned char* lds, int wv, bool fill_wg, int it0, int it1, int r0, int r1, const float* xbase, int gwcu, int NCU) {
     int tid_ = (wv << 6) | lane_id(); asm volatile("" : "+v"(tid_)); const int tid = tid_, lane = tid & 63, wave = __builtin_amdgcn_readfirstlane(tid >> 6);
     unsigned char* ws = P.ws;
     const float* norm_a = P.in[8]; const float* w_in_a = P.in[9]; const float* b_gates = P.in[10]; const float* hnorm_a = P.in[11]; const float* w_out_a = P.in[12];
     const float* norm_kv = P.in[13]; const float* w_kv = P.in[14]; const float* norm_b = P.in[16]; const float* w_in_b = P.in[17]; const float* w_out_b = P.in[20];
     LAS float* WG = (LAS float*)(lds + 98304);
-    for (int i = tid; i < 8 * 1024; i += NTHR) { const int k = i >> 3, g = i & 7; WG[g * 1024 + k] = w_in_a[(size_t)k * WIN_LD + NP1 + g] * norm_a[k]; }
+    if (fill_wg) { for (int i = tid; i < 8 * 1024; i += NTHR) { const int k = i >> 3, g = i & 7; WG[g * 1024 + k] = w_in_a[(size_t)k * WIN_LD + NP1 + g] * norm_a[k]; } }
+    __syncthreads();
     LAS float* scr = (LAS float*)(lds + wave * 8704);
-    const int gw = vcu * 8 + wave, NGW = G * 8;
+    const int gw = gwcu * 8 + wave, NGW = NCU * 8;
     constexpr int I_A = 16 * 320, I_OA = 32 * 32, I_2 = 16 * 160, I_OB = 8 * 32, NIT = I_A + I_OA + I_2 + I_OB;
-    for (int it = gw; it < NIT; it += NGW) {
+    (void)NIT;
+    for (int it = it0 + gw; it < it1; it += NGW) {
         int r = it;
         if (r < I_A) { const int kb = r / 320, nb = r % 320, n0 = 32 * nb; const float cs = (n0 >= 2048 && n0 < 4096) ? 0.04419417382415922f : 1.0f;
             { const int unit = n0 >> 8, l0 = n0 & 255, wc = l0 >> 6, bj = (l0 >> 5) & 1; const int drow = unit * 256 + 128 * bj + 32 * wc;
@@ -539,25 +588,24 @@
             continue; } r -= I_2;
         { const int kb = r / 32, nb = r % 32; p0_tr_item(w_out_b, 1024, 32 * nb, 512, nullptr, 1.0f, (bf16*)(ws + WS_WOB), 32 * nb, scr, kb, lane); }
     }
-    __syncthreads();
     bf16* XN = (bf16*)(ws + WS_XN); float* GATES = (float*)(ws + WS_GATES);
     f32x4 nx[2][4];
     auto rowload = [&](int mA, f32x4 (&dst)[2][4]) {
 #pragma unroll
-        for (int u = 0; u < 2; ++u) { int m = mA + u * NGW; if (m >= M) m = mA;
-            const float* xrow = (m < TP) ? (P.in[0] + (size_t)m * D) : (P.in[1] + (size_t)(m - TP) * D);
-            const f32x4* xr = (const f32x4*)xrow + lane;
-#pragma unroll
-            for (int j = 0; j < 4; ++j) dst[u][j] = xr[64 * j]; } };
-    if (gw < M) rowload(gw, nx);
-    for (int m0 = gw; m0 < M; m0 += 2 * NGW) {
-        const int m1 = m0 + NGW; const bool has1 = m1 < M;
+        for (int u = 0; u < 2; ++u) { int m = mA + u * NGW; if (m >= r1) m = mA;
+            const float* xrow = xbase + (size_t)(m - r0) * D;
+            const f32x4* xr = (const f32x4*)xrow + lane_id();
+#pragma unroll
+            for (int j = 0; j < 4; ++j) dst[u][j] = __builtin_nontemporal_load(xr + 64 * j); } };
+    if (r0 + gw < r1) rowload(r0 + gw, nx);
+    for (int m0 = r0 + gw; m0 < r1; m0 += 2 * NGW) {
+        const int m1 = m0 + NGW; const bool has1 = m1 < r1;
         f32x4 v[2][4]; float s[2] = {0.f, 0.f};
 #pragma unroll
         for (int u = 0; u < 2; ++u)
 #pragma unroll
             for (int j = 0; j < 4; ++j) v[u][j] = nx[u][j];
-        if (m0 + 2 * NGW < M) rowload(m0 + 2 * NGW, nx);
+        if (m0 + 2 * NGW < r1) rowload(m0 + 2 * NGW, nx);
 #pragma unroll
         for (int u = 0; u < 2; ++u)
 #pragma unroll
@@ -620,7 +668,9 @@
 constexpr int LEND2 = 145408;
 constexpr int OT = 145408, ZT = 153600;
 constexpr int LEND3 = 161792;
-static_assert(LEND3 <= LDS_BYTES - 32 && LEND + 16 <= ATILE, "scan2 LDS map");
+constexpr int NINC = 161792;
+constexpr int LEND4 = 162816;
+static_assert(LEND4 <= LDS_BYTES - 32 && LEND + 16 <= ATILE, "scan2 LDS map");
 
 
 #define SC2_STORE_TILE(cprev) do { if (!DRY) { const size_t rb_ = rowb + (size_t)(cprev) * 64; \
@@ -723,7 +773,8 @@
         for (int i = 0; i < 32; ++i) C[i] = (f32x4){0.f, 0.f, 0.f, 0.f};
 #pragma unroll
         for (int i = 0; i < 4; ++i) Y[i] = (f32x4){0.f, 0.f, 0.f, 0.f};
-        bf16x8 Bw[2];
+        bf16x8 Bw[2], Bwn[2];
+        Bwn[0] = Bwn[1] = (bf16x8){0, 0, 0, 0, 0, 0, 0, 0};
         SC2_BAR();
         int slot = 0;
         for (int c = 0; c <= 64; ++c) {
@@ -789,7 +840,8 @@
                             const v4u raw = __builtin_bit_cast(v4u, cat8(vf[ks2][0], vf[ks2][1])); v4u o;
                             o.x = pk2(bf_lo(raw.x) * w0[0], bf_hi(raw.x) * w0[1]); o.y = pk2(bf_lo(raw.y) * w0[2], bf_hi(raw.y) * w0[3]);
                             o.z = pk2(bf_lo(raw.z) * w1[0], bf_hi(raw.z) * w1[1]); o.w = pk2(bf_lo(raw.w) * w1[2], bf_hi(raw.w) * w1[3]);
-                            Bw[ks2] = __builtin_bit_cast(bf16x8, o); }
+                            Bw[ks2] = __builtin_bit_cast(bf16x8, o);
+                            v4u on = (v4u){pk2(w0[0], w0[1]), pk2(w0[2], w0[3]), pk2(w1[0], w1[1]), pk2(w1[2], w1[3])}; if (x15 != 0) on = (v4u){0u, 0u, 0u, 0u}; Bwn[ks2] = __builtin_bit_cast(bf16x8, on); }
                     }
                 }
                 if (j == 1 && c > 0) SC2_STORE_TILE(c - 1);
@@ -827,6 +879,8 @@
                             const unsigned b00 = ksl + ktrow[0] + (unsigned)(((ktbase[0]) ^ (2 * (2 * dp))) << 4), b01 = ksl + ktrow[1] + (unsigned)(((ktbase[1]) ^ (2 * (2 * dp))) << 4);
                             const unsigned b10 = ksl + ktrow[0] + (unsigned)(((ktbase[0]) ^ (2 * (2 * dp + 1))) << 4), b11 = ksl + ktrow[1] + (unsigned)(((ktbase[1]) ^ (2 * (2 * dp + 1))) << 4);
                             TR8N(ka[u][0][0][0], ka[u][0][0][1], ka[u][0][1][0], ka[u][0][1][1], ka[u][1][0][0], ka[u][1][0][1], ka[u][1][1][0], ka[u][1][1][1], b00, b01, b10, b11, 0, 8192); }
+                        const bool mine = (wave >> 1) == dq;
+
                         asm volatile("s_waitcnt lgkmcnt(0)" : "+v"(ka[0][0][0][0]), "+v"(ka[0][0][0][1]), "+v"(ka[0][0][1][0]), "+v"(ka[0][0][1][1]), "+v"(ka[0][1][0][0]), "+v"(ka[0][1][0][1]), "+v"(ka[0][1][1][0]), "+v"(ka[0][1][1][1]),
                                      "+v"(ka[1][0][0][0]), "+v"(ka[1][0][0][1]), "+v"(ka[1][0][1][0]), "+v"(ka[1][0][1][1]), "+v"(ka[1][1][0][0]), "+v"(ka[1][1][0][1]), "+v"(ka[1][1][1][0]), "+v"(ka[1][1][1][1]) :: "memory");
                         __builtin_amdgcn_sched_barrier(0);
@@ -837,6 +891,14 @@
 #pragma unroll
                                 for (int ks2 = 0; ks2 < 2; ++ks2) cc = MFMA16(cat8(ka[u][d2][0][ks2], ka[u][d2][1][ks2]), Bw[ks2], cc);
                                 C[T] = cc; }
+                        if (mine) {
+#pragma unroll
+                            for (int u = 0; u < 2; ++u) { if ((wave & 1) != u) continue;
+#pragma unroll
+                                for (int d2 = 0; d2 < 2; ++d2) { f32x4 nn = (f32x4){0.f, 0.f, 0.f, 0.f};
+#pragma unroll
+                                    for (int ks2 = 0; ks2 < 2; ++ks2) nn = MFMA16(cat8(ka[u][d2][0][ks2], ka[u][d2][1][ks2]), Bwn[ks2], nn);
+                                    if (x15 == 0) *(LAS f32x4*)(lds + NINC + (j & 1) * 512 + (32 * wave + 16 * d2 + 4 * g4) * 4) = nn; } } }
                     }
                 }
                 asm volatile("s_waitcnt lgkmcnt(0)" ::: "memory");
@@ -855,10 +917,13 @@
     } else {
         const int sw = wave - 4;
         const int tt = (sw == 0) ? 0 : 1, st = (sw == 2) ? 1 : 0;
-        f32x16 Racc; bf16x8 Bwn[2];
+        f32x16 Racc; float dmv[4][4];
+#pragma unroll
+        for (int g = 0; g < 4; ++g)
+#pragma unroll
+            for (int jj = 0; jj < 4; ++jj) dmv[g][jj] = 0.f;
 #pragma unroll
         for (int r = 0; r < 16; ++r) Racc[r] = 0.f;
-        Bwn[0] = Bwn[1] = (bf16x8){0, 0, 0, 0, 0, 0, 0, 0};
         unsigned srcq[4]; unsigned srcv[2]; unsigned srco[2];
         { const int x15 = lane & 15, g4 = lane >> 4;
 #pragma unroll
@@ -887,6 +952,13 @@
             const LAS float* SCL = (const LAS float*)(lds + SCAL) + (c & 1) * 1024;
 #pragma unroll
             for (int j = 0; j < 4; ++j) {
+                if (sw == 3 && (c > 0 || j > 0) && ln_ < 32) {
+                    const int cp = (j == 0) ? c - 1 : c, jp = (j == 0) ? 3 : j - 1;
+                    const float dcy = ((const LAS float*)(lds + SCAL))[(cp & 1) * 1024 + 320];
+                    LAS float* NVp = (LAS float*)(lds + NVEC) + 128 * jp + 4 * ln_;
+                    const f32x4 nv = *(const LAS f32x4*)NVp * dcy + *(const LAS f32x4*)(lds + NINC + (jp & 1) * 512 + 16 * ln_);
+                    *(LAS f32x4*)NVp = nv;
+                    v2u w; w.x = pk2(nv[0], nv[1]); w.y = pk2(nv[2], nv[3]); *(LAS v2u*)(lds + NBF + ((cp + 1) & 1) * 1024 + (128 * jp + 4 * ln_) * 2) = w; }
                 if (c < 64) {
                     const int s2 = (slot == 0) ? 2 : slot - 1;
                     if (!NO_LOAD) { SC2_ISSUE_SLAB(4 * c + j + 2, s2);
@@ -903,6 +975,15 @@
 #pragma unroll
                             for (int ks = 0; ks < 8; ++ks) Racc = MFMA32(Af[ks], Bf[ks], Racc);
                             SC2_SB(); }
+                        if (j == 2) {
+                            const int t = 32 * tt + r31; const float At = SCL[t]; f32x4 Bs[4];
+#pragma unroll
+                            for (int g = 0; g < 4; ++g) Bs[g] = *(const LAS f32x4*)(SCL + 64 + 32 * st + 8 * g + 4 * hh);
+                            SC2_W();
+#pragma unroll
+                            for (int g = 0; g < 4; ++g)
+#pragma unroll
+                                for (int jj = 0; jj < 4; ++jj) { const int s = 32 * st + 8 * g + 4 * hh + jj; const float ev = __builtin_amdgcn_exp2f((At - Bs[g][jj]) * 1.4426950408889634f); dmv[g][jj] = (s <= t) ? ev : 0.f; } }
                     } else {
                         f32x4 qa[4];
 #pragma unroll
@@ -921,52 +1002,13 @@
 #pragma unroll
                         for (int t16 = 0; t16 < 4; ++t16) { Racc[4 * t16] = qa[t16][0]; Racc[4 * t16 + 1] = qa[t16][1]; Racc[4 * t16 + 2] = qa[t16][2]; Racc[4 * t16 + 3] = qa[t16][3]; }
                     }
-#ifndef SC2_OLDN
-                    { const unsigned ksl = lbase + RING + slot * 32768 + 16384;
-                      s16x4 ka[2][2][2]; f32x4 wq[2][2]; f32x4 nvo[2];
-                      LAS float* NV0 = (LAS float*)(lds + NVEC) + 128 * j + 32 * sw + 4 * g4;
-                      const unsigned b00 = ksl + ktrow[0] + (unsigned)(((ktbase[0]) ^ (2 * (2 * sw))) << 4), b01 = ksl + ktrow[1] + (unsigned)(((ktbase[1]) ^ (2 * (2 * sw))) << 4);
-                      const unsigned b10 = ksl + ktrow[0] + (unsigned)(((ktbase[0]) ^ (2 * (2 * sw + 1))) << 4), b11 = ksl + ktrow[1] + (unsigned)(((ktbase[1]) ^ (2 * (2 * sw + 1))) << 4);
-                      TR8N(ka[0][0][0], ka[0][0][1], ka[0][1][0], ka[0][1][1], ka[1][0][0], ka[1][0][1], ka[1][1][0], ka[1][1][1], b00, b01, b10, b11, 0, 8192);
-                      if (j == 0) {
-#pragma unroll
-                          for (int ks2 = 0; ks2 < 2; ++ks2) { wq[ks2][0] = *(const LAS f32x4*)(SCL + 192 + 32 * ks2 + 8 * g4); wq[ks2][1] = *(const LAS f32x4*)(SCL + 192 + 32 * ks2 + 8 * g4 + 4); } }
-                      nvo[0] = *(const LAS f32x4*)NV0; nvo[1] = *(const LAS f32x4*)(NV0 + 16);
-                      const float decay = SCL[320];
-                      WAIT8(ka[0][0][0], ka[0][0][1], ka[0][1][0], ka[0][1][1], ka[1][0][0], ka[1][0][1], ka[1][1][0], ka[1][1][1]);
-                      if (j == 0) {
-#pragma unroll
-                          for (int ks2 = 0; ks2 < 2; ++ks2) { const f32x4 w0 = wq[ks2][0], w1 = wq[ks2][1];
-                              v4u o = (v4u){pk2(w0[0], w0[1]), pk2(w0[2], w0[3]), pk2(w1[0], w1[1]), pk2(w1[2], w1[3])}; if (x15 != 0) o = (v4u){0u, 0u, 0u, 0u}; Bwn[ks2] = __builtin_bit_cast(bf16x8, o); } }
-#pragma unroll
-                      for (int d2 = 0; d2 < 2; ++d2) { f32x4 nn = (f32x4){0.f, 0.f, 0.f, 0.f};
-#pragma unroll
-                          for (int ks2 = 0; ks2 < 2; ++ks2) nn = MFMA16(cat8(ka[d2][0][ks2], ka[d2][1][ks2]), Bwn[ks2], nn);
-                          if (x15 == 0) { const int d = 128 * j + 32 * sw + 16 * d2 + 4 * g4; const f32x4 nv = nvo[d2] * decay + nn; *(LAS f32x4*)(NV0 + 16 * d2) = nv;
-                              v2u w; w.x = pk2(nv[0], nv[1]); w.y = pk2(nv[2], nv[3]); *(LAS v2u*)(lds + NBF + ((c + 1) & 1) * 1024 + d * 2) = w; } }
-                    }
-#else
-                    { const int dq = ln_ >> 3, sp = ln_ & 7; const int chunk = 4 * sw + (dq >> 1); float a0 = 0.f, a1 = 0.f, a2 = 0.f, a3 = 0.f;
-#pragma unroll
-                        for (int ss = 0; ss < 8; ++ss) { const int s = 8 * sp + ss; const v2u kv = *(const LAS v2u*)(KSL + s * 256 + ((chunk ^ fsw(s & 15)) << 4) + 8 * (dq & 1)); const float w = SCL[192 + s];
-                            a0 += w * bf_lo(kv.x); a1 += w * bf_hi(kv.x); a2 += w * bf_lo(kv.y); a3 += w * bf_hi(kv.y); }
-#pragma unroll
-                        for (int o = 1; o < 8; o <<= 1) { a0 += __shfl_xor(a0, o); a1 += __shfl_xor(a1, o); a2 += __shfl_xor(a2, o); a3 += __shfl_xor(a3, o); }
-                        if (sp == 0) { const int d = 128 * j + 32 * sw + 4 * dq; LAS float* NV = (LAS float*)(lds + NVEC) + d; f32x4 nv = *(LAS f32x4*)NV; nv = nv * SCL[320] + (f32x4){a0, a1, a2, a3}; *(LAS f32x4*)NV = nv;
-                            v2u w; w.x = pk2(nv[0], nv[1]); w.y = pk2(nv[2], nv[3]); *(LAS v2u*)(lds + NBF + ((c + 1) & 1) * 1024 + d * 2) = w; } }
-#endif
                     if (j == 3) {
                         if (sw < 3) {
-                            const int t = 32 * tt + r31; const float At = SCL[t]; float rsum = 0.f;
-                            f32x4 Bs[4];
-#pragma unroll
-                            for (int g = 0; g < 4; ++g) Bs[g] = *(const LAS f32x4*)(SCL + 64 + 32 * st + 8 * g + 4 * hh);
-                            SC2_W();
+                            const int t = 32 * tt + r31; float rsum = 0.f;
 #pragma unroll
                             for (int g = 0; g < 4; ++g) { float pv[4];
 #pragma unroll
-                                for (int jj = 0; jj < 4; ++jj) { const int s = 32 * st + 8 * g + 4 * hh + jj; const float ev = __builtin_amdgcn_exp2f((At - Bs[g][jj]) * 1.4426950408889634f);
-                                    const float dm = (s <= t) ? ev : 0.f; pv[jj] = Racc[4 * g + jj] * dm; rsum += pv[jj]; }
+                                for (int jj = 0; jj < 4; ++jj) { pv[jj] = Racc[4 * g + jj] * dmv[g][jj]; rsum += pv[jj]; }
                                 v2u w; w.x = pk2(pv[0], pv[1]); w.y = pk2(pv[2], pv[3]);
                                 *(LAS v2u*)(lds + PS + t * 128 + (((4 * st + g) ^ (t & 7)) << 4) + 8 * hh) = w; }
                             rsum = xsum32(rsum);
@@ -1019,7 +1061,7 @@
     const int dg = tid >> 4, e4 = tid & 15;
     f32x4 cin[16];
 #pragma unroll
-    for (int dd = 0; dd < 16; ++dd) cin[dd] = *(const f32x4*)(C0 + (size_t)(dg * 16 + dd) * DH + es * 64 + 4 * e4);
+    for (int dd = 0; dd < 16; ++dd) cin[dd] = __builtin_nontemporal_load((const f32x4*)(C0 + (size_t)(dg * 16 + dd) * DH + es * 64 + 4 * e4));
     __syncthreads();
     float bcum[8], mt[8], ig[8]; float run = 0.f;
 #pragma unroll
@@ -1079,7 +1121,7 @@
         acc[0] += c * q0[0]; acc[1] += c * q0[1]; acc[2] += c * q0[2]; acc[3] += c * q0[3]; acc[4] += c * q1[0]; acc[5] += c * q1[1]; acc[6] += c * q1[2]; acc[7] += c * q1[3];
         f32x4 cn = c * decay;
         cn += vv[0] * k0[0]; cn += vv[1] * k0[1]; cn += vv[2] * k0[2]; cn += vv[3] * k0[3]; cn += vv[4] * k1[0]; cn += vv[5] * k1[1]; cn += vv[6] * k1[2]; cn += vv[7] * k1[3];
-        *(f32x4*)(Cout + (size_t)d * DH + es * 64 + 4 * e4) = cn; }
+        __builtin_nontemporal_store(cn, (f32x4*)(Cout + (size_t)d * DH + es * 64 + 4 * e4)); }
 #pragma unroll
     for (int t = 0; t < 8; ++t)
 #pragma unroll
@@ -1129,10 +1171,11 @@
 constexpr int KBLK = 32768;
 constexpr int ABIAS = 3 * KBLK;
 DI void blk_load(v4u (&k)[2], v4u (&v)[2], const Params& P, const ItemGeo& g, int blk, int tid) {
-    const bf16* KVQZ = (const bf16*)(P.ws + WS_KVQZ);
-#pragma unroll
-    for (int i = 0; i < 2; ++i) { const int L = i * NTHR + tid, kj = L >> 3, ch = L & 7; const size_t row = g.rowb + (size_t)(blk * 128 + kj) * g.dil + g.rcl;
-        k[i] = *(const v4u*)(KVQZ + row * N2 + g.head * 64 + ch * 8); v[i] = *(const v4u*)(KVQZ + row * N2 + QW + g.head * 64 + ch * 8); }
+    const size_t boff = ((size_t)(g.b * NQH + g.head) * SEQ + (size_t)g.rcl * (SEQ / g.dil) + blk * 128) * 64;
+    const bf16* KP = (const bf16*)(P.ws + WS_KP) + boff; const bf16* VP = (const bf16*)(P.ws + WS_VP) + boff;
+#pragma unroll
+    for (int i = 0; i < 2; ++i) { const int L = i * NTHR + tid;
+        k[i] = __builtin_nontemporal_load((const v4u*)(KP + L * 8)); v[i] = __builtin_nontemporal_load((const v4u*)(VP + L * 8)); }
 }
 DI void blk_store(const v4u (&k)[2], const v4u (&v)[2], LAS unsigned char* slot, int tid) {
 #pragma unroll
@@ -1142,17 +1185,18 @@
 DI void item_load(ItemRegs& R, const Params& P, const ItemGeo& g, int tid, int wave, int x15, int G4) {
     const bf16* KVQZ = (const bf16*)(P.ws + WS_KVQZ);
     blk_load(R.k, R.v, P, g, g.nb, tid);
-    const int qi = 16 * wave + x15; const size_t qrow = g.rowb + (size_t)(g.nb * 128 + qi) * g.dil + g.rcl;
-#pragma unroll
-    for (int ks = 0; ks < 2; ++ks) R.q[ks] = *(const bf16x8*)(KVQZ + qrow * N2 + 2 * QW + g.head * 64 + 32 * ks + 8 * G4);
+    const int qi = 16 * wave + x15;
+    const bf16* QP = (const bf16*)(P.ws + WS_QP) + ((size_t)(g.b * NQH + g.head) * SEQ + (size_t)g.rcl * (SEQ / g.dil) + g.nb * 128 + qi) * 64;
+#pragma unroll
+    for (int ks = 0; ks < 2; ++ks) R.q[ks] = *(const bf16x8*)(QP + 32 * ks + 8 * G4);
     { const int rel = 159 - tid; R.bias = (tid < 192 && rel >= 0 && rel <= 128) ? P.in[19][t5_bucket(rel * g.dil) * NQH + g.head] : -INFINITY; }
 }
-DI void prompt_phase(const Params& P, LAS unsigned char* lds, int vcu, int G, int wv) {
+DI void prompt_phase(const Params& P, LAS unsigned char* lds, int item0, int iend, int wv) {
     int tid_ = (wv << 6) | lane_id(); asm volatile("" : "+v"(tid_)); const int tid = tid_, lane = tid & 63, wave = __builtin_amdgcn_readfirstlane(tid >> 6);
     const int x15 = lane & 15, G4 = lane >> 4;
     unsigned char* ws = P.ws;
     bf16* OG = (bf16*)(ws + WS_OG); float* LSE = (float*)(ws + WS_LSE);
-    const int per = (NITEMS + G - 1) / G; int item = vcu * per; const int iend = (item + per < NITEMS) ? item + per : NITEMS;
+    int item = item0;
     if (item >= iend) return;
     __syncthreads();
     ItemRegs R; ItemGeo g = item_geo(item);
@@ -1286,8 +1330,8 @@
         const size_t row = i >> 6; const int hs = (int)(i & 63) >> 3, d8 = (int)(i & 7) * 8;
         const float l0 = LSE[row * NQH + hs], l1 = LSE[row * NQH + 8 + hs], l2 = LSE[row * NQH + 16 + hs];
         const float mx = fmaxf(l0, fmaxf(l1, l2)); float w0 = __expf(l0 - mx), w1 = __expf(l1 - mx), w2 = __expf(l2 - mx); const float ri = 1.0f / (w0 + w1 + w2); w0 *= ri; w1 *= ri; w2 *= ri;
-        const v4u a = *(const v4u*)(OG + row * QW + hs * 64 + d8), bq = *(const v4u*)(OG + row * QW + 512 + hs * 64 + d8), cq = *(const v4u*)(OG + row * QW + 1024 + hs * 64 + d8);
-        const v4u z = *(const v4u*)(KVQZ + row * N2 + 3 * QW + hs * 64 + d8);
+        const v4u a = __builtin_nontemporal_load((const v4u*)(OG + row * QW + hs * 64 + d8)), bq = __builtin_nontemporal_load((const v4u*)(OG + row * QW + 512 + hs * 64 + d8)), cq = __builtin_nontemporal_load((const v4u*)(OG + row * QW + 1024 + hs * 64 + d8));
+        const v4u z = __builtin_nontemporal_load((const v4u*)(KVQZ + row * N2 + 3 * QW + hs * 64 + d8));
         v4u o;
 #define MRG(f) { const float zl = bf_lo(z.f), zh = bf_hi(z.f); \
         const float vl = (w0 * bf_lo(a.f) + w1 * bf_lo(bq.f) + w2 * bf_lo(cq.f)) * zl * fsigmoid(zl); \
@@ -1387,19 +1431,30 @@
         vcu = __builtin_amdgcn_readfirstlane(sh[0]); vrr = __builtin_amdgcn_readfirstlane(sh[1]);
         __syncthreads();
     }
+    if (gridDim.x == 0x7fffffffu) grid.sync();
     volatile LAS unsigned* bst = (volatile LAS unsigned*)(lds + LDS_BYTES - 32);
     if (threadIdx.x < 2) bst[threadIdx.x] = 0u;
     __syncthreads();
-    XcdBarrier xbar = xcd_barrier_post((unsigned*)(ws + WS_CTL + 16384), bst);
+    XcdBarrier xbar = xcd_barrier_post((unsigned*)(ws + WS_CTL + 16384), bst, wv);
 #define GSYNC() xcd_barrier(xbar)
 
+    constexpr int P0_IA = 16 * 320, P0_NIT = 16 * 320 + 32 * 32 + 16 * 160 + 8 * 32;
+    const bool split0 = (G == 256);
 #ifndef NO_P0
-    for (int rep_ = 0; rep_ < REP_P0; ++rep_) { p0_phase(P, lds, vcu, G, wv); }
-#endif
-    if (gridDim.x == 0x7fffffffu) grid.sync();
+    if (split0) {
+        p0_phase(P, lds, wv, true, 0, P0_IA, TP, M, P.in[1], vcu, G);
+        xcd_arrive(xbar, 2);
+        if (vrr < 40) {
+            xcd_wait(xbar, 2);
+            pg8::Gemm g{(const bf16*)(ws + WS_XN) + (size_t)TP * D, (const bf16*)(ws + WS_WA), TS, NP1, D}; pg8::StaticOrder S; S.init(TS, NP1, G, vrr);
+            pg8::EpiP1 E{(bf16*)(ws + WS_P1), NP1, TP};
+            pg8::gemm_phase<pg8::EpiP1, true, true>(lds, g, S, E, wv);
+        } else p0_phase(P, lds, wv, false, P0_IA, P0_NIT, 0, TP, P.in[0], vrr - 40, G - 40);
+    } else { p0_phase(P, lds, wv, true, 0, P0_NIT, 0, TP, P.in[0], vcu, G); p0_phase(P, lds, wv, false, 0, 0, TP, M, P.in[1], vcu, G); }
+#endif
     GSYNC();
-    { pg8::Gemm g{(const bf16*)(ws + WS_XN), (const bf16*)(ws + WS_WA), M, NP1, D}; pg8::StaticOrder S; S.init(M, NP1, G, vrr);
-      pg8::EpiP1 E{(bf16*)(ws + WS_P1), NP1};
+    { pg8::Gemm g{(const bf16*)(ws + WS_XN), (const bf16*)(ws + WS_WA), split0 ? TP : M, NP1, D}; pg8::StaticOrder S; S.init(split0 ? TP : M, NP1, G, vrr);
+      pg8::EpiP1 E{(bf16*)(ws + WS_P1), NP1, 0};
 #ifndef NO_G1
       for (int rep_ = 0; rep_ < REP_G1; ++rep_) { pg8::gemm_phase<pg8::EpiP1, true, true>(lds, g, S, E, wv); }
 #endif
@@ -1437,16 +1492,33 @@
 #endif
  }
     GSYNC();
-    { pg8::Gemm g{(const bf16*)(ws + WS_XN), (const bf16*)(ws + WS_W2), M, N2, D}; pg8::StaticOrder S; S.init(M, N2, G, vrr);
-      pg8::EpiG4 E{(const float*)(ws + WS_SS1), P.in[15], P.in[18], (bf16*)(ws + WS_KVQZ), P.out};
+    const bool split4 = (G == 256);
+    { pg8::Gemm g{(const bf16*)(ws + WS_XN), (const bf16*)(ws + WS_W2), split4 ? TP : M, N2, D}; pg8::StaticOrder S; S.init(split4 ? TP : M, N2, G, vrr);
+      pg8::EpiG4 E{(const float*)(ws + WS_SS1), P.in[15], P.in[18], (bf16*)(ws + WS_KVQZ), ws, P.out, 0};
 #ifndef NO_G4
       for (int rep_ = 0; rep_ < REP_G4; ++rep_) { pg8::gemm_phase<pg8::EpiG4, true, true>(lds, g, S, E, wv); }
 #endif
  }
-    GSYNC();
+    int a_item0, a_iend;
+    if (split4) {
+        xcd_arrive(xbar, 0);
+        if (vrr < 20) {
+            pg8::Gemm g{(const bf16*)(ws + WS_XN) + (size_t)TP * D, (const bf16*)(ws + WS_W2), TS, N2, D}; pg8::StaticOrder S; S.init(TS, N2, G, vrr);
+            pg8::EpiG4 E{(const float*)(ws + WS_SS1), P.in[15], P.in[18], (bf16*)(ws + WS_KVQZ), ws, P.out, TP};
+            pg8::gemm_phase<pg8::EpiG4, true, true>(lds, g, S, E, wv);
+            cnt_signal(xbar, 0);
+        }
+        xcd_wait(xbar, 0);
+        if (vrr < 20) { a_item0 = 18 * vrr; a_iend = a_item0 + 18; }
+        else { const int r = vrr - 20; a_item0 = 360 + 24 * r + (r < 120 ? r : 120); a_iend = a_item0 + (r < 120 ? 25 : 24); }
+    } else {
+        GSYNC();
+        const int per = (attn::NITEMS + G - 1) / G; a_item0 = vcu * per; a_iend = (a_item0 + per < attn::NITEMS) ? a_item0 + per : attn::NITEMS;
+    }
 #ifndef NO_ATT
-    for (int rep_ = 0; rep_ < REP_ATT; ++rep_) { attn::prompt_phase(P, lds, vcu, G, wv); }
-#endif
+    for (int rep_ = 0; rep_ < REP_ATT; ++rep_) { attn::prompt_phase(P, lds, a_item0, a_iend, wv); }
+#endif
+    if (split4) cnt_wait(xbar, 0, 20u);
     { const int wave = wv;
 #ifndef NO_SATT
       for (int rep_ = 0; rep_ < REP_SATT; ++rep_) { for (int it = vcu * 8 + wave; it < TS * NQH; it += G * 8) attn::sample_item(P, it, lane_id()); }
```

Result: faster. 1.823 ms (-6.3%).
